# Optimization experiments

Hardware: AMD Instinct MI355X
Metric: run time of the kernel (lower is better)

## Reference

```python
"""One inference step of a 2-layer hybrid decoder trunk with parallel head groups
(RWKV-7 | GLA | Gated DeltaNet | Mamba-2 SSD) in every layer, a squared-ReLU MLP
channel mixer, pre-RMSNorm with adaLN shift/scale/gate conditioning, and a final RMSNorm.

Inputs:
  x_prompt (BATCH, SEQ, D_MODEL), x_sample (DEC_BATCH, DEC_SEQ, D_MODEL)
  state_rwkv_shift (DEPTH, DEC_BATCH, RWKV_COLS)            last projected RWKV row (token shift)
  state_rwkv_wkv   (DEPTH, DEC_BATCH, NH, HEAD_DIM, HEAD_DIM) RWKV-7 state [v, k]
  state_gla        (DEPTH, DEC_BATCH, NH, HEAD_DIM, HEAD_DIM) GLA state [k, v]
  state_dn_conv    (DEPTH, DEC_BATCH, DN_CONV-1, 3*GROUP_WIDTH) last raw q/k/v rows
  state_dn         (DEPTH, DEC_BATCH, NH, HEAD_DIM, HEAD_DIM) gated-delta state [k, v]
  state_ssm_conv   (DEPTH, DEC_BATCH, SSM_CONV-1, SSM_XBC)    last raw x/B/C rows
  state_ssm        (DEPTH, DEC_BATCH, NH, HEAD_DIM, SSM_STATE) SSD state [p, n]
  c_prompt (BATCH, D_MODEL), c_sample (DEC_BATCH, D_MODEL), then weights (leading DEPTH axis).
Output tuple:
  (y_prompt (BATCH,SEQ,D_MODEL), y_sample (DEC_BATCH,DEC_SEQ,D_MODEL),
   7 prompt states in the layouts above with DEC_BATCH -> BATCH
   (p_shift, p_wkv, p_gla, p_dn_conv, p_dn, p_ssm_conv, p_ssm),
   7 updated sample states in the layouts above
   (s_shift, s_wkv, s_gla, s_dn_conv, s_dn, s_ssm_conv, s_ssm))
"""
import math
import jax, jax.numpy as jnp
from jax import lax

D_MODEL = 1024
BATCH = 8
SEQ = 2048
DEPTH = 2
DEC_BATCH = 128
DEC_SEQ = 8

N_MIXERS = 4
NH = 4
GROUP_WIDTH = D_MODEL // N_MIXERS
HEAD_DIM = GROUP_WIDTH // NH
MIX_WIDTH = N_MIXERS * GROUP_WIDTH
D_FF = 4 * D_MODEL
EPS = 1e-6

RWKV_R_W = 32
RWKV_R_A = 32
RWKV_R_G = 64
RWKV_GN_EPS = 64e-5
GLA_R = 16
GLA_CHUNK = 16
GLA_GATE_NORM = 16.0
DN_CONV = 4
DN_CHUNK = 64
SSM_STATE = 128
SSM_GROUPS = 2
SSM_CONV = 4
SSM_CHUNK = 64
SSM_XBC = GROUP_WIDTH + 2 * SSM_GROUPS * SSM_STATE

RWKV_SIZES = (GROUP_WIDTH, GROUP_WIDTH, GROUP_WIDTH, RWKV_R_W, RWKV_R_A, RWKV_R_G)
GLA_SIZES = (GROUP_WIDTH, GROUP_WIDTH, GROUP_WIDTH, GROUP_WIDTH, GLA_R)
DN_SIZES = (3 * GROUP_WIDTH, GROUP_WIDTH, NH, NH)
SSM_SIZES = (GROUP_WIDTH, SSM_XBC, NH)
RWKV_COLS = sum(RWKV_SIZES)
GLA_COLS = sum(GLA_SIZES)
DN_COLS = sum(DN_SIZES)
SSM_COLS = sum(SSM_SIZES)
IN_SIZES = (RWKV_COLS, GLA_COLS, DN_COLS, SSM_COLS)
P_TOTAL = sum(IN_SIZES)


F32 = jnp.float32


def split_last(x, sizes):
    offs, acc = [], 0
    for s in sizes[:-1]:
        acc += s
        offs.append(acc)
    return jnp.split(x, offs, axis=-1)


def heads(t):
    return t.reshape(t.shape[:-1] + (NH, HEAD_DIM))


def rmsnorm(x, w):
    xf = x.astype(F32)
    return (xf * lax.rsqrt(jnp.mean(xf * xf, -1, keepdims=True) + EPS)).astype(x.dtype) * w


def group_rmsnorm(y, w, n_groups):
    shp = y.shape
    yg = y.reshape(shp[:-1] + (n_groups, shp[-1] // n_groups)).astype(F32)
    yg = yg * lax.rsqrt(jnp.mean(yg * yg, -1, keepdims=True) + EPS)
    return yg.reshape(shp) * w


def l2norm(t):
    return t * lax.rsqrt(jnp.sum(t * t, -1, keepdims=True) + EPS)


def causal_conv(x, prev, w):
    K, T = w.shape[0], x.shape[1]
    xp = jnp.concatenate([prev, x], axis=1)
    y = sum(xp[:, i:i + T] * w[i] for i in range(K))
    return y, xp[:, T:]


def to_chunks(t, C):
    B, T, H = t.shape[:3]
    t = t.reshape((B, T // C, C, H) + t.shape[3:])
    return jnp.moveaxis(t, (1, 3), (0, 2))


def from_chunks(t):
    t = jnp.moveaxis(t, (0, 2), (1, 3))
    return t.reshape((t.shape[0], t.shape[1] * t.shape[2]) + t.shape[3:])


def seg_decay(cum):
    C = cum.shape[-1]
    mask = jnp.tril(jnp.ones((C, C), bool))
    diff = cum[..., :, None] - cum[..., None, :]
    return jnp.where(mask, jnp.exp(jnp.where(mask, diff, 0.0)), 0.0)


def rwkv7_mix(u, shift0, S0, mu, w0, w2, a0, a2, g2, k_k, k_a, r_k, ln_w, ln_b):
    odt = u.dtype
    u = u.astype(F32)
    B, T, _ = u.shape
    u_prev = jnp.concatenate([shift0.astype(F32)[:, None], u[:, :-1]], axis=1)
    xs = u + (u_prev - u) * mu
    r, k, v, xw, xa, xg = split_last(xs, RWKV_SIZES)
    log_w = -jax.nn.softplus(-(w0 + jnp.tanh(xw) @ w2)) - 0.5
    decay = jnp.exp(-jnp.exp(log_w))
    a = jax.nn.sigmoid(a0 + xa @ a2)
    g = jax.nn.sigmoid(xg) @ g2
    kk = l2norm(heads(k * k_k))
    k = k * (1 + (a - 1) * k_a)
    r, k, v, decay, a = (heads(t) for t in (r, k, v, decay, a))

    def step(S, inp):
        r_t, w_t, k_t, v_t, kk_t, a_t = inp
        Skk = jnp.einsum('bhvk,bhk->bhv', S, kk_t)
        S = (S * w_t[:, :, None, :] - Skk[..., None] * (kk_t * a_t)[:, :, None, :]
             + v_t[..., None] * k_t[:, :, None, :])
        return S, jnp.einsum('bhvk,bhk->bhv', S, r_t)

    seq = tuple(jnp.swapaxes(t, 0, 1) for t in (r, decay, k, v, kk, a))
    S, y = lax.scan(step, S0.astype(F32), seq)
    y = jnp.swapaxes(y, 0, 1)
    m = jnp.mean(y, -1, keepdims=True)
    var = jnp.mean(jnp.square(y - m), -1, keepdims=True)
    y = (y - m) * lax.rsqrt(var + RWKV_GN_EPS) * ln_w.reshape(NH, HEAD_DIM) + ln_b.reshape(NH, HEAD_DIM)
    y = y + jnp.sum(r * k * r_k.reshape(NH, HEAD_DIM), -1, keepdims=True) * v
    y = y.reshape(B, T, GROUP_WIDTH) * g
    return y.astype(odt), u[:, -1].astype(odt), S.astype(odt)


def gla_chunked(q, k, v, la, S0):
    C = math.gcd(q.shape[1], GLA_CHUNK)
    q, k, v, la = (to_chunks(t, C) for t in (q, k, v, la))
    b = jnp.cumsum(la, -2)
    last = b[..., -1:, :]
    q_in, k_in, k_out = q * jnp.exp(b), k * jnp.exp(-b), k * jnp.exp(last - b)
    causal = jnp.tril(jnp.ones((C, C), bool))
    A = jnp.where(causal, jnp.einsum('nbhid,nbhjd->nbhij', q_in, k_in), 0.0)
    o_intra = A @ v

    def step(S, inp):
        q_c, k_c, v_c, last_c, o_c = inp
        o = o_c + q_c @ S
        S = S * jnp.exp(last_c)[..., 0, :, None] + jnp.einsum('bhjd,bhjv->bhdv', k_c, v_c)
        return S, o

    S, o = lax.scan(step, S0, (q_in, k_out, v, last, o_intra))
    return from_chunks(o), S


def gla_mix(u, S0, gk_w2, gk_b, norm_w):
    odt = u.dtype
    u = u.astype(F32)
    B, T, _ = u.shape
    q, k, v, g, gl = split_last(u, GLA_SIZES)
    la = jax.nn.log_sigmoid(gl @ gk_w2 + gk_b) / GLA_GATE_NORM
    o, S = gla_chunked(heads(q) * HEAD_DIM ** -0.5, heads(k), heads(v), heads(la), S0.astype(F32))
    o = group_rmsnorm(o.reshape(B, T, GROUP_WIDTH), norm_w, NH) * jax.nn.silu(g)
    return o.astype(odt), S.astype(odt)


def gated_delta_chunked(q, k, v, g, beta, S0):
    C = math.gcd(q.shape[1], DN_CHUNK)
    q, k, v = (to_chunks(t, C) for t in (q, k, v))
    g, beta = to_chunks(g, C), to_chunks(beta, C)
    cum = jnp.cumsum(g, -1)
    L = seg_decay(cum)
    kb = k * beta[..., None]
    eye = jnp.eye(C, dtype=q.dtype)
    strict = jnp.tril(jnp.ones((C, C), bool), -1)
    M = jnp.where(strict, jnp.einsum('nbhid,nbhjd->nbhij', kb, k) * L, 0.0)
    Tm = lax.linalg.triangular_solve(eye + M, jnp.broadcast_to(eye, M.shape),
                                     left_side=True, lower=True, unit_diagonal=True)
    u = Tm @ (v * beta[..., None])
    w = Tm @ (kb * jnp.exp(cum)[..., None])
    A = jnp.einsum('nbhid,nbhjd->nbhij', q, k) * L

    def step(S, inp):
        q_c, k_c, u_c, w_c, A_c, cum_c = inp
        v_new = u_c - w_c @ S
        o = (q_c * jnp.exp(cum_c)[..., None]) @ S + A_c @ v_new
        last = cum_c[..., -1]
        S = (S * jnp.exp(last)[..., None, None]
             + jnp.einsum('bhjd,bhjv->bhdv', k_c * jnp.exp(last[..., None] - cum_c)[..., None], v_new))
        return S, o

    S, o = lax.scan(step, S0, (q, k, u, w, A, cum))
    return from_chunks(o), S


def deltanet_mix(u, conv0, S0, conv_w, A_log, dt_bias, norm_w):
    odt = u.dtype
    u = u.astype(F32)
    B, T, _ = u.shape
    qkv, z, a_in, b_in = split_last(u, DN_SIZES)
    qkv, conv1 = causal_conv(qkv, conv0.astype(F32), conv_w)
    q, k, v = split_last(jax.nn.silu(qkv), (GROUP_WIDTH,) * 3)
    q = l2norm(heads(q)) * HEAD_DIM ** -0.5
    k = l2norm(heads(k))
    beta = jax.nn.sigmoid(b_in)
    g = -jnp.exp(A_log) * jax.nn.softplus(a_in + dt_bias)
    o, S = gated_delta_chunked(q, k, heads(v), g, beta, S0.astype(F32))
    o = group_rmsnorm(o.reshape(B, T, GROUP_WIDTH), norm_w, NH) * jax.nn.silu(z)
    return o.astype(odt), conv1.astype(odt), S.astype(odt)


def ssd_chunked(xdt, la, Bh, Ch, S0):
    C = math.gcd(xdt.shape[1], SSM_CHUNK)
    xdt, Bh, Ch = (to_chunks(t, C) for t in (xdt, Bh, Ch))
    cum = jnp.cumsum(to_chunks(la, C), -1)
    L = seg_decay(cum)
    y_intra = (jnp.einsum('nbhis,nbhjs->nbhij', Ch, Bh) * L) @ xdt

    def step(S, inp):
        x_c, B_c, C_c, cum_c, y_c = inp
        last = cum_c[..., -1]
        y = y_c + jnp.exp(cum_c)[..., None] * jnp.einsum('bhis,bhps->bhip', C_c, S)
        S = (S * jnp.exp(last)[..., None, None]
             + jnp.einsum('bhjp,bhjs->bhps', x_c * jnp.exp(last[..., None] - cum_c)[..., None], B_c))
        return S, y

    S, y = lax.scan(step, S0, (xdt, Bh, Ch, cum, y_intra))
    return from_chunks(y), S


def ssd_mix(u, conv0, S0, conv_w, conv_b, dt_bias, A_log, D_skip, norm_w):
    odt = u.dtype
    u = u.astype(F32)
    B, T, _ = u.shape
    z, xbc, dt_raw = split_last(u, SSM_SIZES)
    xbc, conv1 = causal_conv(xbc, conv0.astype(F32), conv_w)
    xs, Bm, Cm = split_last(jax.nn.silu(xbc + conv_b),
                            (GROUP_WIDTH, SSM_GROUPS * SSM_STATE, SSM_GROUPS * SSM_STATE))
    rep = NH // SSM_GROUPS
    Bh = jnp.repeat(Bm.reshape(B, T, SSM_GROUPS, SSM_STATE), rep, axis=2)
    Ch = jnp.repeat(Cm.reshape(B, T, SSM_GROUPS, SSM_STATE), rep, axis=2)
    dt = jax.nn.softplus(dt_raw + dt_bias)
    la = dt * -jnp.exp(A_log)
    xh = heads(xs)
    y, S = ssd_chunked(xh * dt[..., None], la, Bh, Ch, S0.astype(F32))
    y = y + D_skip[:, None] * xh
    y = group_rmsnorm(y.reshape(B, T, GROUP_WIDTH) * jax.nn.silu(z), norm_w, SSM_GROUPS)
    return y.astype(odt), conv1.astype(odt), S.astype(odt)


def layer(x, c, states, p):
    shift0, wkv0, gla0, dnconv0, dn0, ssmconv0, ssm0 = states
    mod = jnp.einsum('bd,de->be', jax.nn.silu(c), p['ada_w']) + p['ada_b']
    sh1, sc1, gt1, sh2, sc2, gt2 = (m[:, None, :] for m in jnp.split(mod, 6, axis=-1))
    h = rmsnorm(x, p['norm1_w']) * (1 + sc1) + sh1
    u = jnp.einsum('btd,de->bte', h, p['w_in'])
    u_a, u_b, u_c, u_d = split_last(u, IN_SIZES)
    y_a, shift1, wkv1 = rwkv7_mix(u_a, shift0, wkv0, p['rwkv_mu'], p['rwkv_w0'], p['rwkv_w2'],
                                  p['rwkv_a0'], p['rwkv_a2'], p['rwkv_g2'], p['rwkv_k_k'],
                                  p['rwkv_k_a'], p['rwkv_r_k'], p['rwkv_ln_w'], p['rwkv_ln_b'])
    y_b, gla1 = gla_mix(u_b, gla0, p['gla_gk_w2'], p['gla_gk_b'], p['gla_norm_w'])
    y_c, dnconv1, dn1 = deltanet_mix(u_c, dnconv0, dn0, p['dn_conv_w'], p['dn_A_log'],
                                     p['dn_dt_bias'], p['dn_norm_w'])
    y_d, ssmconv1, ssm1 = ssd_mix(u_d, ssmconv0, ssm0, p['ssm_conv_w'], p['ssm_conv_b'],
                                  p['ssm_dt_bias'], p['ssm_A_log'], p['ssm_D'], p['ssm_norm_w'])
    y = jnp.concatenate([y_a, y_b, y_c, y_d], -1) @ p['w_out']
    x = x + gt1 * y
    h = rmsnorm(x, p['norm2_w']) * (1 + sc2) + sh2
    f = jnp.square(jax.nn.relu(h @ p['w_up'])) @ p['w_down']
    x = x + gt2 * f
    return x, (shift1, wkv1, gla1, dnconv1, dn1, ssmconv1, ssm1)


def trunk(x, c, states, P, final_norm_w):
    new = []
    for l in range(DEPTH):
        x, s = layer(x, c, tuple(st[l] for st in states), {n: w[l] for n, w in P.items()})
        new.append(s)
    y = rmsnorm(x, final_norm_w)
    return y, tuple(jnp.stack([s[i] for s in new]) for i in range(len(states)))


def setup_inputs(seed: int = 0) -> dict:
    key = jax.random.key(seed)
    ks = iter(jax.random.split(key, 64))
    def nrm(shape, s=1.0):
        return s * jax.random.normal(next(ks), shape, F32)
    def unif(shape, lo, hi):
        return jax.random.uniform(next(ks), shape, F32, lo, hi)
    L, GW = DEPTH, GROUP_WIDTH
    dn_dt = jnp.exp(unif((L, NH), math.log(1e-3), math.log(1e-1)))
    ssm_dt = jnp.exp(unif((L, NH), math.log(1e-3), math.log(1e-1)))
    inp = {}
    inp['x_prompt'] = nrm((BATCH, SEQ, D_MODEL))
    inp['x_sample'] = nrm((DEC_BATCH, DEC_SEQ, D_MODEL))
    inp['state_rwkv_shift'] = nrm((L, DEC_BATCH, RWKV_COLS))
    inp['state_rwkv_wkv'] = nrm((L, DEC_BATCH, NH, HEAD_DIM, HEAD_DIM), 0.1)
    inp['state_gla'] = nrm((L, DEC_BATCH, NH, HEAD_DIM, HEAD_DIM), 0.1)
    inp['state_dn_conv'] = nrm((L, DEC_BATCH, DN_CONV - 1, 3 * GW))
    inp['state_dn'] = nrm((L, DEC_BATCH, NH, HEAD_DIM, HEAD_DIM), 0.1)
    inp['state_ssm_conv'] = nrm((L, DEC_BATCH, SSM_CONV - 1, SSM_XBC))
    inp['state_ssm'] = nrm((L, DEC_BATCH, NH, HEAD_DIM, SSM_STATE), 0.1)
    inp['c_prompt'] = nrm((BATCH, D_MODEL))
    inp['c_sample'] = nrm((DEC_BATCH, D_MODEL))
    inp['ada_w'] = nrm((L, D_MODEL, 6 * D_MODEL), 0.3 * D_MODEL ** -0.5)
    inp['ada_b'] = nrm((L, 6 * D_MODEL), 0.02)
    inp['norm1_w'] = 1.0 + nrm((L, D_MODEL), 0.02)
    inp['norm2_w'] = 1.0 + nrm((L, D_MODEL), 0.02)
    inp['w_in'] = nrm((L, D_MODEL, P_TOTAL), D_MODEL ** -0.5)
    inp['w_out'] = nrm((L, MIX_WIDTH, D_MODEL), MIX_WIDTH ** -0.5)
    inp['w_up'] = nrm((L, D_MODEL, D_FF), D_MODEL ** -0.5)
    inp['w_down'] = nrm((L, D_FF, D_MODEL), D_FF ** -0.5)
    inp['rwkv_mu'] = unif((L, RWKV_COLS), 0.0, 1.0)
    inp['rwkv_w0'] = nrm((L, GW), 0.5)
    inp['rwkv_w2'] = nrm((L, RWKV_R_W, GW), 0.5 * RWKV_R_W ** -0.5)
    inp['rwkv_a0'] = nrm((L, GW), 0.1)
    inp['rwkv_a2'] = nrm((L, RWKV_R_A, GW), RWKV_R_A ** -0.5)
    inp['rwkv_g2'] = nrm((L, RWKV_R_G, GW), RWKV_R_G ** -0.5)
    inp['rwkv_k_k'] = 0.85 + nrm((L, GW), 0.05)
    inp['rwkv_k_a'] = 1.0 + nrm((L, GW), 0.05)
    inp['rwkv_r_k'] = nrm((L, GW), 0.1)
    inp['rwkv_ln_w'] = 1.0 + nrm((L, GW), 0.02)
    inp['rwkv_ln_b'] = nrm((L, GW), 0.01)
    inp['gla_gk_w2'] = nrm((L, GLA_R, GW), GLA_R ** -0.5)
    inp['gla_gk_b'] = nrm((L, GW), 0.5)
    inp['gla_norm_w'] = 1.0 + nrm((L, GW), 0.02)
    inp['dn_conv_w'] = nrm((L, DN_CONV, 3 * GW), 0.5)
    inp['dn_A_log'] = jnp.log(unif((L, NH), 1.0, 16.0))
    inp['dn_dt_bias'] = dn_dt + jnp.log(-jnp.expm1(-dn_dt))
    inp['dn_norm_w'] = 1.0 + nrm((L, GW), 0.02)
    inp['ssm_conv_w'] = nrm((L, SSM_CONV, SSM_XBC), 0.5)
    inp['ssm_conv_b'] = nrm((L, SSM_XBC), 0.01)
    inp['ssm_dt_bias'] = ssm_dt + jnp.log(-jnp.expm1(-ssm_dt))
    inp['ssm_A_log'] = jnp.log(unif((L, NH), 1.0, 16.0))
    inp['ssm_D'] = 1.0 + nrm((L, NH), 0.1)
    inp['ssm_norm_w'] = 1.0 + nrm((L, GW), 0.02)
    inp['final_norm_w'] = 1.0 + nrm((D_MODEL,), 0.02)
    return inp


def reference(x_prompt, x_sample, state_rwkv_shift, state_rwkv_wkv, state_gla, state_dn_conv,
              state_dn, state_ssm_conv, state_ssm, c_prompt, c_sample,
              ada_w, ada_b, norm1_w, norm2_w, w_in, w_out, w_up, w_down,
              rwkv_mu, rwkv_w0, rwkv_w2, rwkv_a0, rwkv_a2, rwkv_g2, rwkv_k_k, rwkv_k_a, rwkv_r_k,
              rwkv_ln_w, rwkv_ln_b, gla_gk_w2, gla_gk_b, gla_norm_w,
              dn_conv_w, dn_A_log, dn_dt_bias, dn_norm_w,
              ssm_conv_w, ssm_conv_b, ssm_dt_bias, ssm_A_log, ssm_D, ssm_norm_w, final_norm_w):
    P = dict(ada_w=ada_w, ada_b=ada_b, norm1_w=norm1_w, norm2_w=norm2_w, w_in=w_in, w_out=w_out,
             w_up=w_up, w_down=w_down, rwkv_mu=rwkv_mu, rwkv_w0=rwkv_w0, rwkv_w2=rwkv_w2,
             rwkv_a0=rwkv_a0, rwkv_a2=rwkv_a2, rwkv_g2=rwkv_g2, rwkv_k_k=rwkv_k_k, rwkv_k_a=rwkv_k_a,
             rwkv_r_k=rwkv_r_k, rwkv_ln_w=rwkv_ln_w, rwkv_ln_b=rwkv_ln_b, gla_gk_w2=gla_gk_w2,
             gla_gk_b=gla_gk_b, gla_norm_w=gla_norm_w, dn_conv_w=dn_conv_w, dn_A_log=dn_A_log,
             dn_dt_bias=dn_dt_bias, dn_norm_w=dn_norm_w, ssm_conv_w=ssm_conv_w, ssm_conv_b=ssm_conv_b,
             ssm_dt_bias=ssm_dt_bias, ssm_A_log=ssm_A_log, ssm_D=ssm_D, ssm_norm_w=ssm_norm_w)
    sample_states = (state_rwkv_shift, state_rwkv_wkv, state_gla, state_dn_conv,
                     state_dn, state_ssm_conv, state_ssm)
    prompt_states = tuple(jnp.zeros((DEPTH, x_prompt.shape[0]) + s.shape[2:], x_prompt.dtype)
                          for s in sample_states)
    y_prompt, ps = trunk(x_prompt, c_prompt, prompt_states, P, final_norm_w)
    y_sample, ss = trunk(x_sample, c_sample, sample_states, P, final_norm_w)
    p_shift, p_wkv, p_gla, p_dn_conv, p_dn, p_ssm_conv, p_ssm = ps
    s_shift, s_wkv, s_gla, s_dn_conv, s_dn, s_ssm_conv, s_ssm = ss
    return (y_prompt, y_sample, p_shift, p_wkv, p_gla, p_dn_conv, p_dn, p_ssm_conv, p_ssm,
            s_shift, s_wkv, s_gla, s_dn_conv, s_dn, s_ssm_conv, s_ssm)
```

## Files before the change

### kernel.hip

```cpp
#include <hip/hip_runtime.h>
#include <hip/hip_cooperative_groups.h>
#include <cstdio>
#include <cstdint>
namespace cg = cooperative_groups;

namespace pg8 {
#define PG8_LAS __attribute__((address_space(3)))
typedef unsigned short bf16_t;
typedef short bf16x8 __attribute__((ext_vector_type(8)));
typedef float f32x4 __attribute__((ext_vector_type(4)));
typedef unsigned u32x4 __attribute__((ext_vector_type(4)));
constexpr int BM = 256, BK = 64, HALF = 128, HTB = HALF * BK * 2, STAGE_BYTES = 8 * HTB, NXCD = 8, WGM = 8;

__host__ __device__ __forceinline__ int lds_byte(int r, int c) { const int st = (r >> 4) * 2 + (c >> 5), rr = r & 15, cc = c & 31, ob = rr * 64 + cc * 2; return st * 1024 + (ob ^ (((ob >> 9) & 1) << 5)); }
__host__ __device__ __forceinline__ void stage_rc(int b, int& R, int& C) { const int st = b / 1024, sb = b % 1024, swz = sb ^ (((sb >> 9) & 1) << 5); R = (st >> 1) * 16 + swz / 64; C = (st & 1) * 32 + (swz % 64) / 2; }
__host__ __device__ __forceinline__ int perm32(int rho) { const int n = rho >> 4, i = rho & 15; return 8 * (i >> 2) + 4 * n + (i & 3); }

struct Unit { int pm, pn, pk; };
struct Gemm { const bf16_t* A; const bf16_t* Bt; int M, N, K, ld; };

struct StaticOrder {
    int nM, nN, nK, ntile, nwg, G, c;
    __host__ __device__ void init(int M, int N, int nK_, int G_, int c_) { nM = M / BM; nN = N / BM; nK = nK_; ntile = nM * nN; nwg = ntile * nK; G = G_; c = c_; }
    __host__ __device__ bool next(int i, Unit& u) const {
        const long L = (long)i * G + c; if (L >= nwg) return false;
        int wgid = (int)L; { const int q = nwg / NXCD, r = nwg % NXCD, xcd = wgid % NXCD, off = wgid / NXCD; wgid = (xcd < r ? xcd * (q + 1) : r * (q + 1) + (xcd - r) * q) + off; }
        u.pk = wgid / ntile; wgid -= u.pk * ntile;
        const int nig = WGM * nN, gid = wgid / nig, fm = gid * WGM, gsz = (nM - fm) < WGM ? (nM - fm) : WGM;
        u.pm = fm + ((wgid % nig) % gsz); u.pn = (wgid % nig) / gsz; return true;
    }
    __device__ __forceinline__ void a_ready(const Unit&) const {}
    __device__ __forceinline__ void done(const Unit&) const {}
};
__device__ __forceinline__ unsigned cvt_pk_bf16(float lo, float hi) { unsigned r; asm volatile("v_cvt_pk_bf16_f32 %0, %1, %2" : "=v"(r) : "v"(lo), "v"(hi)); return r; }

template <int ACT  > struct EpiBf16 {
    static constexpr bool PERM = true, AFTER_DRAIN = false;
    bf16_t* O; int ldc;
    __device__ __forceinline__ void operator()(const f32x4 (&acc)[2][2][4][2], const Unit& u, int wr, int wc, int fr, int fq) const {
        const int row0 = u.pm * BM + wr * 64 + fr, col0 = u.pn * BM + wc * 32 + 8 * fq;
#pragma unroll
        for (int ai = 0; ai < 2; ++ai)
#pragma unroll
            for (int m = 0; m < 4; ++m) { bf16_t* rowp = O + (size_t)(row0 + ai * HALF + m * 16) * ldc + col0;
#pragma unroll
                for (int bj = 0; bj < 2; ++bj) { f32x4 v0 = acc[ai][bj][m][0], v1 = acc[ai][bj][m][1];
                    if (ACT == 2) {
#pragma unroll
                        for (int j = 0; j < 4; ++j) { float a = fmaxf(v0[j], 0.f), b = fmaxf(v1[j], 0.f); v0[j] = a * a; v1[j] = b * b; } }
                    u32x4 w; w.x = cvt_pk_bf16(v0[0], v0[1]); w.y = cvt_pk_bf16(v0[2], v0[3]); w.z = cvt_pk_bf16(v1[0], v1[1]); w.w = cvt_pk_bf16(v1[2], v1[3]);
                    *(u32x4*)(rowp + bj * HALF) = w; } }
    }
};
template <bool SRCF32> struct EpiRes {
    static constexpr bool PERM = true, AFTER_DRAIN = false;
    const float* srcF; bf16_t* X; const float* gate;
    __device__ __forceinline__ void operator()(const f32x4 (&acc)[2][2][4][2], const Unit& u, int wr, int wc, int fr, int fq) const {
        const int row0 = u.pm * BM + wr * 64 + fr, col0 = u.pn * BM + wc * 32 + 8 * fq;
#pragma unroll
        for (int ai = 0; ai < 2; ++ai)
#pragma unroll
            for (int m = 0; m < 4; ++m) { const int row = row0 + ai * HALF + m * 16;
                const int cond = row < 16384 ? (row >> 11) : 8 + ((row - 16384) >> 3);
                const float* g = gate + (size_t)cond * 6144; bf16_t* d = X + (size_t)row * 1024;
#pragma unroll
                for (int bj = 0; bj < 2; ++bj) { const int c = col0 + bj * HALF; const f32x4 g0 = *(const f32x4*)(g + c), g1 = *(const f32x4*)(g + c + 4);
                    f32x4 x0, x1;
                    if (SRCF32) { const float* s = srcF + (size_t)row * 1024 + c; x0 = *(const f32x4*)s; x1 = *(const f32x4*)(s + 4); }
                    else { const u32x4 w = *(const u32x4*)(d + c);
                        x0 = (f32x4){__builtin_bit_cast(float, w.x << 16), __builtin_bit_cast(float, w.x & 0xffff0000u), __builtin_bit_cast(float, w.y << 16), __builtin_bit_cast(float, w.y & 0xffff0000u)};
                        x1 = (f32x4){__builtin_bit_cast(float, w.z << 16), __builtin_bit_cast(float, w.z & 0xffff0000u), __builtin_bit_cast(float, w.w << 16), __builtin_bit_cast(float, w.w & 0xffff0000u)}; }
                    x0 += g0 * acc[ai][bj][m][0]; x1 += g1 * acc[ai][bj][m][1];
                    u32x4 o; o.x = cvt_pk_bf16(x0[0], x0[1]); o.y = cvt_pk_bf16(x0[2], x0[3]); o.z = cvt_pk_bf16(x1[0], x1[1]); o.w = cvt_pk_bf16(x1[2], x1[3]);
                    *(u32x4*)(d + c) = o; } }
    }
};

struct SampleSplitOrder {
    int G, c;
    __device__ bool next(int i, Unit& u) const { const int L = i * G + c; if (L >= 64) return false; u.pk = L & 3; const int t = L >> 2; u.pm = 64 + (t >> 2); u.pn = t & 3; return true; }
    __device__ __forceinline__ void a_ready(const Unit&) const {}
    __device__ __forceinline__ void done(const Unit&) const {}
};
struct EpiPart {
    static constexpr bool PERM = true, AFTER_DRAIN = false;
    float* P;
    __device__ __forceinline__ void operator()(const f32x4 (&acc)[2][2][4][2], const Unit& u, int wr, int wc, int fr, int fq) const {
        const int row0 = (u.pm - 64) * BM + wr * 64 + fr, col0 = u.pn * BM + wc * 32 + 8 * fq;
#pragma unroll
        for (int ai = 0; ai < 2; ++ai)
#pragma unroll
            for (int m = 0; m < 4; ++m) { float* d = P + ((size_t)u.pk * 1024 + row0 + ai * HALF + m * 16) * 1024 + col0;
#pragma unroll
                for (int bj = 0; bj < 2; ++bj) { *(f32x4*)(d + bj * HALF) = acc[ai][bj][m][0]; *(f32x4*)(d + bj * HALF + 4) = acc[ai][bj][m][1]; } }
    }
};

struct SampleTilesOrder {
    int Gs, cs, nN;
    __device__ bool next(int i, Unit& u) const { if (cs < 0) return false; const int L = i * Gs + cs; if (L >= 4 * nN) return false; u.pk = 0; u.pm = 64 + L / nN; u.pn = L % nN; return true; }
    __device__ __forceinline__ void a_ready(const Unit&) const {}
    __device__ __forceinline__ void done(const Unit&) const {}
};

template <class Epi, class Sched, bool ALIGN_EPI = false, bool SP2 = false>
__device__ __forceinline__ void gemm_phase(PG8_LAS unsigned char* lds, const Gemm g, const Sched& S, const Epi& E) {
    int tid_ = threadIdx.x; asm volatile("" : "+v"(tid_));
    const int tid = tid_, wid = __builtin_amdgcn_readfirstlane(tid >> 6), lane = tid & 63, wr = wid >> 2, wc = wid & 3, fr = lane & 15, fq = lane >> 4;
    const int K = g.ld, nt = g.K / BK; const size_t kspl = (size_t)g.K * 2;
    unsigned voffA[2], voffB[2];
#pragma unroll
    for (int i = 0; i < 2; ++i) { int R, C; stage_rc(tid * 16 + i * 8192, R, C); const int Rb = Epi::PERM ? ((R & ~31) + perm32(R & 31)) : R;
        voffA[i] = (unsigned)(R * K + C) * 2u; voffB[i] = (unsigned)(Rb * K + C) * 2u; }
    const size_t kstep = (size_t)(BK * 2);
    const size_t hstep = (size_t)HALF * K * 2;
    const size_t tstep = 2 * hstep;
    const unsigned ldsw = (unsigned)wid * 1024u;
    const int aoff = lds_byte(wr * 64 + fr, fq * 8), boff = lds_byte(wc * 32 + fr, fq * 8);
#define PG8_SA(b, h) (((b) * 2 + (h)) * HTB)
#define PG8_SB(b, h) ((4 + (b) * 2 + (h)) * HTB)
#define PG8_STAGE(bufoff, gbase, voff) do { _Pragma("unroll") for (int _i = 0; _i < 2; ++_i) \
        __builtin_amdgcn_global_load_lds((const unsigned*)((const char*)(gbase) + (voff)[_i]), (PG8_LAS unsigned*)(lds + (bufoff) + ldsw + _i * 8192), 16, 0, 0); } while (0)
#define PG8_LDA(dst, b, h) do { _Pragma("unroll") for (int m = 0; m < 4; ++m) _Pragma("unroll") for (int k = 0; k < 2; ++k) dst[m][k] = *(const PG8_LAS bf16x8*)(lds + PG8_SA(b, h) + aoff + m * 2048 + k * 1024); } while (0)
#define PG8_LDB(dst, b, h) do { _Pragma("unroll") for (int n = 0; n < 2; ++n) _Pragma("unroll") for (int k = 0; k < 2; ++k) dst[n][k] = *(const PG8_LAS bf16x8*)(lds + PG8_SB(b, h) + boff + n * 2048 + k * 1024); } while (0)
#define PG8_MMA(ai, bj, At, Bt) do { __builtin_amdgcn_s_setprio(1); _Pragma("unroll") for (int m = 0; m < 4; ++m) _Pragma("unroll") for (int n = 0; n < 2; ++n) _Pragma("unroll") for (int k = 0; k < 2; ++k) \
        acc[ai][bj][m][n] = __builtin_amdgcn_mfma_f32_16x16x32_bf16(Bt[n][k], At[m][k], acc[ai][bj][m][n], 0, 0, 0); __builtin_amdgcn_s_setprio(0); } while (0)
#define PG8_WAIT_V(n) asm volatile("s_waitcnt vmcnt(" #n ")" ::: "memory")
#define PG8_WAIT_L(n) asm volatile("s_waitcnt lgkmcnt(" #n ")" ::: "memory")
#define PG8_BAR __builtin_amdgcn_s_barrier()
#define PG8_SCHED __builtin_amdgcn_sched_barrier(0)
    Unit cur, nxt; int ui = 0;
    if (!S.next(0, cur)) return;
    f32x4 acc[2][2][4][2];
#pragma unroll
    for (int a = 0; a < 2; ++a)
#pragma unroll
        for (int b = 0; b < 2; ++b)
#pragma unroll
            for (int m = 0; m < 4; ++m)
#pragma unroll
                for (int n = 0; n < 2; ++n) acc[a][b][m][n] = (f32x4){0.f, 0.f, 0.f, 0.f};
    bf16x8 At[4][2], B0[2][2], B1[2][2];
    const char* cA = (const char*)g.A + (size_t)cur.pm * tstep + (size_t)cur.pk * kspl; const char* cB = (const char*)g.Bt + (size_t)cur.pn * tstep + (size_t)cur.pk * kspl;
    S.a_ready(cur);
    if constexpr (SP2) {
        PG8_STAGE(PG8_SB(0, 0), cB, voffB); PG8_STAGE(PG8_SB(0, 1), cB + hstep, voffB); PG8_STAGE(PG8_SA(0, 0), cA, voffA); PG8_STAGE(PG8_SA(0, 1), cA + hstep, voffA);
        if (wr == 1) PG8_BAR;
        PG8_WAIT_V(2); PG8_BAR;
        PG8_STAGE(PG8_SB(1, 0), cB + kstep, voffB); PG8_STAGE(PG8_SA(1, 0), cA + kstep, voffA); PG8_STAGE(PG8_SB(1, 1), cB + hstep + kstep, voffB);
        PG8_WAIT_V(6); PG8_BAR;
    } else {
        PG8_STAGE(PG8_SB(0, 0), cB, voffB); PG8_STAGE(PG8_SA(0, 0), cA, voffA); PG8_STAGE(PG8_SB(0, 1), cB + hstep, voffB); PG8_STAGE(PG8_SA(0, 1), cA + hstep, voffA);
        if (wr == 1) PG8_BAR;
        PG8_WAIT_V(4); PG8_BAR;
        PG8_STAGE(PG8_SB(1, 0), cB + kstep, voffB); PG8_STAGE(PG8_SA(1, 0), cA + kstep, voffA); PG8_STAGE(PG8_SB(1, 1), cB + hstep + kstep, voffB);
        PG8_WAIT_V(6); PG8_BAR;
    }
    for (;;) {
        const bool has_next = S.next(ui + 1, nxt);
        const char* nA = has_next ? (const char*)g.A + (size_t)nxt.pm * tstep + (size_t)nxt.pk * kspl : cA; const char* nB = has_next ? (const char*)g.Bt + (size_t)nxt.pn * tstep + (size_t)nxt.pk * kspl : cB;
        for (int t = 0; t < nt; t += 2) {
            const bool last = (t == nt - 2);
            const char* a1 = cA + (size_t)(t + 1) * kstep;
            const char* a2 = last ? nA : cA + (size_t)(t + 2) * kstep; const char* b2 = last ? nB : cB + (size_t)(t + 2) * kstep;
            const char* a3 = a2 + kstep; const char* b3 = b2 + kstep;
            if (last && has_next) S.a_ready(nxt);
            if constexpr (SP2) {
            PG8_LDB(B0, 0, 0); PG8_LDB(B1, 0, 1); PG8_SCHED; PG8_LDA(At, 0, 0); PG8_STAGE(PG8_SA(1, 1), a1 + hstep, voffA);
            PG8_WAIT_V(8); PG8_WAIT_L(0); PG8_BAR; PG8_MMA(0, 0, At, B0); PG8_MMA(0, 1, At, B1); PG8_BAR; PG8_SCHED;
            PG8_LDA(At, 0, 1); PG8_STAGE(PG8_SB(0, 0), b2, voffB); PG8_STAGE(PG8_SB(0, 1), b2 + hstep, voffB); PG8_STAGE(PG8_SA(0, 0), a2, voffA);
            PG8_WAIT_V(8); PG8_WAIT_L(0); PG8_BAR; PG8_MMA(1, 0, At, B0); PG8_MMA(1, 1, At, B1); PG8_BAR; PG8_SCHED;
            PG8_LDB(B0, 1, 0); PG8_LDB(B1, 1, 1); PG8_SCHED; PG8_LDA(At, 1, 0); PG8_STAGE(PG8_SA(0, 1), a2 + hstep, voffA);
            PG8_WAIT_V(8); PG8_WAIT_L(0); PG8_BAR; PG8_MMA(0, 0, At, B0); PG8_MMA(0, 1, At, B1); PG8_BAR; PG8_SCHED;
            PG8_LDA(At, 1, 1); PG8_STAGE(PG8_SB(1, 0), b3, voffB); PG8_STAGE(PG8_SB(1, 1), b3 + hstep, voffB); PG8_STAGE(PG8_SA(1, 0), a3, voffA);
            PG8_WAIT_V(8); PG8_WAIT_L(0); PG8_BAR; PG8_MMA(1, 0, At, B0); PG8_MMA(1, 1, At, B1); PG8_BAR; PG8_SCHED;
            } else {
            PG8_LDB(B0, 0, 0); PG8_SCHED; PG8_LDA(At, 0, 0); PG8_STAGE(PG8_SA(1, 1), a1 + hstep, voffA);
            PG8_WAIT_L(8); PG8_BAR; PG8_WAIT_L(0); PG8_MMA(0, 0, At, B0); PG8_BAR; PG8_SCHED;
            PG8_LDB(B1, 0, 1); PG8_STAGE(PG8_SB(0, 0), b2, voffB);
            PG8_BAR; PG8_WAIT_L(0); PG8_MMA(0, 1, At, B1); PG8_BAR;
            PG8_LDA(At, 0, 1); PG8_STAGE(PG8_SA(0, 0), a2, voffA);
            PG8_BAR; PG8_WAIT_L(0); PG8_MMA(1, 0, At, B0); PG8_BAR; PG8_SCHED;
            PG8_STAGE(PG8_SB(0, 1), b2 + hstep, voffB);
            PG8_WAIT_V(6); PG8_BAR; PG8_MMA(1, 1, At, B1); PG8_BAR;
            PG8_LDB(B0, 1, 0); PG8_SCHED; PG8_LDA(At, 1, 0); PG8_STAGE(PG8_SA(0, 1), a2 + hstep, voffA);
            PG8_WAIT_L(8); PG8_BAR; PG8_WAIT_L(0); PG8_MMA(0, 0, At, B0); PG8_BAR; PG8_SCHED;
            PG8_LDB(B1, 1, 1); PG8_STAGE(PG8_SB(1, 0), b3, voffB);
            PG8_BAR; PG8_WAIT_L(0); PG8_MMA(0, 1, At, B1); PG8_BAR;
            PG8_LDA(At, 1, 1); PG8_STAGE(PG8_SA(1, 0), a3, voffA);
            PG8_BAR; PG8_WAIT_L(0); PG8_MMA(1, 0, At, B0); PG8_BAR; PG8_SCHED;
            PG8_STAGE(PG8_SB(1, 1), b3 + hstep, voffB);
            PG8_WAIT_V(6); PG8_BAR; PG8_MMA(1, 1, At, B1); PG8_BAR;
            }
        }
        if constexpr (ALIGN_EPI) { if (wr == 0) PG8_BAR; }
        if constexpr (!Epi::AFTER_DRAIN) { E(acc, cur, wr, wc, fr, fq); S.done(cur); }
        if (!has_next) break;
#pragma unroll
        for (int a = 0; a < 2; ++a)
#pragma unroll
            for (int b = 0; b < 2; ++b)
#pragma unroll
                for (int m = 0; m < 4; ++m)
#pragma unroll
                    for (int n = 0; n < 2; ++n) acc[a][b][m][n] = (f32x4){0.f, 0.f, 0.f, 0.f};
        cur = nxt; cA = nA; cB = nB; ++ui;
        if constexpr (ALIGN_EPI) { if (wr == 1) PG8_BAR; }
    }
    PG8_WAIT_V(0);
    if constexpr (!ALIGN_EPI) { if (wr == 0) PG8_BAR; }
    PG8_BAR;
    if constexpr (Epi::AFTER_DRAIN) { E.fused(acc, cur, wr, wc, fr, fq, lds, wid, lane); S.done(cur); }
#undef PG8_SA
#undef PG8_SB
#undef PG8_STAGE
#undef PG8_LDA
#undef PG8_LDB
#undef PG8_MMA
#undef PG8_WAIT_V
#undef PG8_WAIT_L
#undef PG8_BAR
#undef PG8_SCHED
}
}

typedef unsigned short bf16;
#define LAS __attribute__((address_space(3)))
typedef float f32x4 __attribute__((ext_vector_type(4)));
constexpr int DM = 1024, TP = 2048, BP = 8, BS = 128, TS = 8, MP = BP * TP, MS = BS * TS, MROWS = MP + MS, UP = 4096, PT = 3996, DFF = 4096;
constexpr int CA = 0, CB = 896, CC = 1936, CD = 2968;
constexpr int NTHR = 512, NWAVES = 8;
constexpr int LDS_BYTES = 135168;
constexpr size_t MiB = 1u << 20;
constexpr size_t WS_BAR = 59 * MiB + 512 * 1024;
constexpr size_t WS_WTIN = 0, WS_WTOUT = 16 * MiB, WS_WTUP = 20 * MiB, WS_WTDN = 36 * MiB, WS_MOD = 52 * MiB, WS_AUX = 59 * MiB, WS_H = 60 * MiB, WS_U = 94 * MiB, WS_PART = 230 * MiB, WS_X16 = 246 * MiB, WS_END = 280 * MiB;
static_assert(WS_MOD + (size_t)2 * 136 * 6144 * 4 <= WS_AUX && WS_AUX + (size_t)MROWS * 4 * 4 <= WS_H && WS_H + (size_t)MROWS * DM * 2 <= WS_U && WS_U + (size_t)MROWS * UP * 2 <= WS_PART, "ws map");
constexpr size_t O_PSHIFT = (size_t)MROWS * DM, O_PWKV = O_PSHIFT + 2 * 8 * 896, O_PGLA = O_PWKV + 2 * 8 * 4 * 4096, O_PDNC = O_PGLA + 2 * 8 * 4 * 4096, O_PDN = O_PDNC + 2 * 8 * 3 * 768,
                 O_PSSC = O_PDN + 2 * 8 * 4 * 4096, O_PSSM = O_PSSC + 2 * 8 * 3 * 768, O_SSHIFT = O_PSSM + 2 * 8 * 4 * 8192, O_SWKV = O_SSHIFT + 2 * 128 * 896, O_SGLA = O_SWKV + (size_t)2 * 128 * 4 * 4096,
                 O_SDNC = O_SGLA + (size_t)2 * 128 * 4 * 4096, O_SDN = O_SDNC + 2 * 128 * 3 * 768, O_SSSC = O_SDN + (size_t)2 * 128 * 4 * 4096, O_SSSM = O_SSSC + 2 * 128 * 3 * 768, O_TOTAL = O_SSSM + (size_t)2 * 128 * 4 * 8192;

#define GASP __attribute__((address_space(1)))
template <class T> __device__ __forceinline__ T* as_global(T* q) { return (T*)(GASP T*)(unsigned long long)q; }
struct KP {
    struct In { const float* v[44]; __device__ __forceinline__ const float* operator[](int i) const { return as_global(v[i]); } } in;
    struct Out { float* v; __device__ __forceinline__ operator float*() const { return as_global(v); } } out;
    struct Ws { unsigned char* v; __device__ __forceinline__ operator unsigned char*() const { return as_global(v); } } ws;
};

__device__ __forceinline__ int otid() { int t = threadIdx.x; asm volatile("" : "+v"(t)); return t; }
__device__ __forceinline__ float bf2f(bf16 h) { return __builtin_bit_cast(float, (unsigned)h << 16); }
__device__ __forceinline__ unsigned f2bf(float f) { unsigned u = __builtin_bit_cast(unsigned, f); return (u + 0x7fffu + ((u >> 16) & 1u)) >> 16; }
__device__ __forceinline__ unsigned pk2(float lo, float hi) { unsigned r; asm("v_cvt_pk_bf16_f32 %0, %1, %2" : "=v"(r) : "v"(lo), "v"(hi)); return r; }
typedef short bf16x8v __attribute__((ext_vector_type(8)));
__device__ __forceinline__ uint4 pack8f(const float* s) { uint4 v; v.x = pk2(s[0], s[1]); v.y = pk2(s[2], s[3]); v.z = pk2(s[4], s[5]); v.w = pk2(s[6], s[7]); return v; }
template <int CTRL> __device__ __forceinline__ float dppf(float x) { return __builtin_bit_cast(float, __builtin_amdgcn_mov_dpp(__builtin_bit_cast(int, x), CTRL, 0xf, 0xf, true)); }
__device__ __forceinline__ float red16(float v) { v += dppf<0xB1>(v); v += dppf<0x4E>(v); v += dppf<0x141>(v); v += dppf<0x128>(v); return v; }
__device__ __forceinline__ float wave_sum(float v) { v = red16(v); v += __shfl_xor(v, 16); v += __shfl_xor(v, 32); return v; }
__device__ __forceinline__ float sigmoidf_(float x) { return __builtin_amdgcn_rcpf(1.f + __expf(-x)); }
__device__ __forceinline__ float siluf_(float x) { return x * __builtin_amdgcn_rcpf(1.f + __expf(-x)); }
__device__ __forceinline__ float softplusf_(float x) { return fmaxf(x, 0.f) + __logf(1.f + __expf(-fabsf(x))); }
__device__ __forceinline__ float tanhf_(float x) { return 1.f - 2.f * __builtin_amdgcn_rcpf(__expf(2.f * x) + 1.f); }

__device__ __forceinline__ void transpose_item(const float* W, int K, int N, bf16* WT, float* scr, int item, int nblk, int lane) {
    const int kb = item / nblk, nb = item % nblk, k0 = 64 * kb, n0 = 32 * nb;
    const int kr = lane >> 3, c4 = (lane & 7) * 4; const bool ok = n0 + c4 < N;
    f32x4 v[8];
#pragma unroll
    for (int i = 0; i < 8; ++i) v[i] = ok ? *(const f32x4*)(W + (size_t)(k0 + i * 8 + kr) * N + n0 + c4) : (f32x4){0.f, 0.f, 0.f, 0.f};
#pragma unroll
    for (int i = 0; i < 8; ++i) { float* d = scr + (i * 8 + kr) * 33 + c4; d[0] = v[i][0]; d[1] = v[i][1]; d[2] = v[i][2]; d[3] = v[i][3]; }
    __builtin_amdgcn_s_waitcnt(0); __builtin_amdgcn_wave_barrier();
    const int c = lane & 7;
#pragma unroll
    for (int j = 0; j < 4; ++j) { const int nn = (lane >> 3) + 8 * j; const float* s = scr + (8 * c) * 33 + nn;
        uint4 o; o.x = pk2(s[0 * 33], s[1 * 33]); o.y = pk2(s[2 * 33], s[3 * 33]); o.z = pk2(s[4 * 33], s[5 * 33]); o.w = pk2(s[6 * 33], s[7 * 33]);
        *(uint4*)(WT + (size_t)(n0 + nn) * K + k0 + 8 * c) = o; }
    __builtin_amdgcn_s_waitcnt(0); __builtin_amdgcn_wave_barrier();
}

__device__ __forceinline__ void phase_p0(const KP& p, float* sm) {
    const int tid = otid(), lane = tid & 63, wv = tid >> 6, G = gridDim.x;
    { bf16* AS = (bf16*)sm; const int nt = wv & 3, mh = wv >> 2, n = lane & 15, fq = lane >> 4;
      for (int u = blockIdx.x; u < 2 * 96; u += G) {
        const int l = u / 96, n0 = (u % 96) * 64 + nt * 16 + n;
        const float* W = p.in[11] + (size_t)l * DM * 6144 + n0;
        f32x4 acc[5];
#pragma unroll
        for (int m = 0; m < 5; ++m) acc[m] = (f32x4){0.f, 0.f, 0.f, 0.f};
        float wb[2][8];
#pragma unroll
        for (int ks = 0; ks < 2; ++ks)
#pragma unroll
            for (int j = 0; j < 8; ++j) wb[ks][j] = W[(size_t)(ks * 32 + fq * 8 + j) * 6144];
        for (int kc = 0; kc < DM; kc += 64) {
            __syncthreads();
            for (int i = tid; i < 144 * 32; i += NTHR) { const int r = i >> 5, k = (i & 31) * 2;
                float c0 = 0.f, c1 = 0.f;
                if (r < 8) { const float2 c = *(const float2*)(p.in[9] + (size_t)r * DM + kc + k); c0 = siluf_(c.x); c1 = siluf_(c.y); }
                else if (r < 136) { const float2 c = *(const float2*)(p.in[10] + (size_t)(r - 8) * DM + kc + k); c0 = siluf_(c.x); c1 = siluf_(c.y); }
                *(unsigned*)(AS + r * 72 + k) = pk2(c0, c1); }
            __syncthreads();
            bf16x8v B[2];
#pragma unroll
            for (int ks = 0; ks < 2; ++ks) { const uint4 t = pack8f(wb[ks]); B[ks] = __builtin_bit_cast(bf16x8v, t); }
            if (kc + 64 < DM) {
#pragma unroll
                for (int ks = 0; ks < 2; ++ks)
#pragma unroll
                    for (int j = 0; j < 8; ++j) wb[ks][j] = W[(size_t)(kc + 64 + ks * 32 + fq * 8 + j) * 6144]; }
#pragma unroll
            for (int ks = 0; ks < 2; ++ks)
#pragma unroll
                for (int m = 0; m < 5; ++m) { const int mt = mh * 5 + m; if (mt < 9) { const bf16x8v A = *(const bf16x8v*)(AS + (mt * 16 + n) * 72 + ks * 32 + fq * 8);
                    acc[m] = __builtin_amdgcn_mfma_f32_16x16x32_bf16(A, B[ks], acc[m], 0, 0, 0); } }
        }
        const float bias = p.in[12][(size_t)l * 6144 + n0];
        float* M = (float*)(p.ws + WS_MOD) + (size_t)l * 136 * 6144 + n0;
#pragma unroll
        for (int m = 0; m < 5; ++m) { const int mt = mh * 5 + m;
#pragma unroll
            for (int i = 0; i < 4; ++i) { const int row = mt * 16 + fq * 4 + i; if (mt < 9 && row < 136) M[(size_t)row * 6144] = acc[m][i] + bias; } }
      }
      __syncthreads(); }
    const int gw = blockIdx.x * NWAVES + wv, NGW = G * NWAVES;
    float* scr = sm + wv * (64 * 33);
    constexpr int I_IN = 16 * 128, I_OUT = 16 * 32, I_UP = 16 * 128, I_DN = 64 * 32, I_L = I_IN + I_OUT + I_UP + I_DN;
    for (int it = gw; it < 2 * I_L; it += NGW) {
        const int l = it / I_L; int r = it % I_L;
        if (r < I_IN) { transpose_item(p.in[15] + (size_t)l * DM * PT, DM, PT, (bf16*)(p.ws + WS_WTIN) + (size_t)l * UP * DM, scr, r, 128, lane); continue; } r -= I_IN;
        if (r < I_OUT) { transpose_item(p.in[16] + (size_t)l * DM * DM, DM, DM, (bf16*)(p.ws + WS_WTOUT) + (size_t)l * DM * DM, scr, r, 32, lane); continue; } r -= I_OUT;
        if (r < I_UP) { transpose_item(p.in[17] + (size_t)l * DM * DFF, DM, DFF, (bf16*)(p.ws + WS_WTUP) + (size_t)l * DFF * DM, scr, r, 128, lane); continue; } r -= I_UP;
        transpose_item(p.in[18] + (size_t)l * DFF * DM, DFF, DM, (bf16*)(p.ws + WS_WTDN) + (size_t)l * DM * DFF, scr, r, 32, lane);
    }
    __syncthreads();
}

__device__ __forceinline__ void load_xrow(f32x4 (&v)[4], const float* xf, const bf16* x16, int lane) {
    if (xf) {
#pragma unroll
        for (int j = 0; j < 4; ++j) v[j] = *(const f32x4*)(xf + lane * 4 + 256 * j); }
    else {
#pragma unroll
        for (int j = 0; j < 4; ++j) { const uint2 w = *(const uint2*)(x16 + lane * 4 + 256 * j);
            v[j] = (f32x4){__builtin_bit_cast(float, w.x << 16), __builtin_bit_cast(float, w.x & 0xffff0000u), __builtin_bit_cast(float, w.y << 16), __builtin_bit_cast(float, w.y & 0xffff0000u)}; } }
}
__device__ __forceinline__ void phase_norm(const KP& p, const float* xPf, const float* xSf, const float* nw, const float* modl, int sh_off, int sc_off, int gate_off) {
    const int tid = otid(), lane = tid & 63, wv = tid >> 6; const int gw = blockIdx.x * NWAVES + wv, NGW = gridDim.x * NWAVES;
    bf16* H = (bf16*)(p.ws + WS_H); bf16* X16 = (bf16*)(p.ws + WS_X16);
    f32x4 v[4], vn[4];
#define NRM_LOAD(dst, row) load_xrow(dst, (row) < MP ? (xPf ? xPf + (size_t)(row) * DM : nullptr) : (xSf ? xSf + (size_t)((row) - MP) * DM : nullptr), X16 + (size_t)(row) * DM, lane)
    if (gw < MROWS) NRM_LOAD(v, gw);
    for (int row = gw; row < MROWS; row += NGW) {
        if (row + NGW < MROWS) NRM_LOAD(vn, row + NGW);
        const int cond = row < MP ? (row >> 11) : 8 + ((row - MP) >> 3);
        const float* md = modl + (size_t)cond * 6144;
        if (row >= MP && gate_off != -1) {
            const float* P = (const float*)(p.ws + WS_PART) + (size_t)(row - MP) * DM; bf16* xo_ = X16 + (size_t)row * DM;
#pragma unroll
            for (int j = 0; j < 4; ++j) { const int c = lane * 4 + 256 * j; const f32x4 g = *(const f32x4*)(md + gate_off + c);
                const f32x4 sp = (*(const f32x4*)(P + c) + *(const f32x4*)(P + (size_t)1024 * DM + c)) + (*(const f32x4*)(P + (size_t)2048 * DM + c) + *(const f32x4*)(P + (size_t)3072 * DM + c));
                v[j] += g * sp; uint2 o; o.x = pk2(v[j][0], v[j][1]); o.y = pk2(v[j][2], v[j][3]); *(uint2*)(xo_ + c) = o; } }
        float ss = 0.f;
#pragma unroll
        for (int j = 0; j < 4; ++j) ss += v[j][0] * v[j][0] + v[j][1] * v[j][1] + v[j][2] * v[j][2] + v[j][3] * v[j][3];
        const float rs = rsqrtf(wave_sum(ss) * (1.f / DM) + 1e-6f);
#pragma unroll
        for (int j = 0; j < 4; ++j) { const int c = lane * 4 + 256 * j; const f32x4 w = *(const f32x4*)(nw + c), sc = *(const f32x4*)(md + sc_off + c), sh = *(const f32x4*)(md + sh_off + c);
            const f32x4 h = v[j] * rs * w * (sc + 1.f) + sh;
            uint2 o; o.x = pk2(h[0], h[1]); o.y = pk2(h[2], h[3]); *(uint2*)(H + (size_t)row * DM + c) = o; }
#pragma unroll
        for (int j = 0; j < 4; ++j) v[j] = vn[j];
    }
#undef NRM_LOAD
}
__device__ __forceinline__ void phase_final(const KP& p) {
    const int tid = otid(), lane = tid & 63, wv = tid >> 6; const int gw = blockIdx.x * NWAVES + wv, NGW = gridDim.x * NWAVES;
    const float* nw = p.in[43]; const bf16* X16 = (const bf16*)(p.ws + WS_X16);
    f32x4 v[4], vn[4];
    if (gw < MROWS) load_xrow(v, nullptr, X16 + (size_t)gw * DM, lane);
    for (int row = gw; row < MROWS; row += NGW) {
        float* x = p.out + (size_t)row * DM;
        if (row + NGW < MROWS) load_xrow(vn, nullptr, X16 + (size_t)(row + NGW) * DM, lane);
        if (row >= MP) { const float* P = (const float*)(p.ws + WS_PART) + (size_t)(row - MP) * DM; const float* md = (const float*)(p.ws + WS_MOD) + ((size_t)136 + 8 + ((row - MP) >> 3)) * 6144 + 5120;
#pragma unroll
            for (int j = 0; j < 4; ++j) { const int c = lane * 4 + 256 * j; const f32x4 g = *(const f32x4*)(md + c);
                const f32x4 sp = (*(const f32x4*)(P + c) + *(const f32x4*)(P + (size_t)1024 * DM + c)) + (*(const f32x4*)(P + (size_t)2048 * DM + c) + *(const f32x4*)(P + (size_t)3072 * DM + c));
                v[j] += g * sp; } }
        float ss = 0.f;
#pragma unroll
        for (int j = 0; j < 4; ++j) ss += v[j][0] * v[j][0] + v[j][1] * v[j][1] + v[j][2] * v[j][2] + v[j][3] * v[j][3];
        const float rs = rsqrtf(wave_sum(ss) * (1.f / DM) + 1e-6f);
#pragma unroll
        for (int j = 0; j < 4; ++j) { const int c = lane * 4 + 256 * j; *(f32x4*)(x + c) = v[j] * rs * *(const f32x4*)(nw + c); }
#pragma unroll
        for (int j = 0; j < 4; ++j) v[j] = vn[j];
    }
}

typedef float f32x2 __attribute__((ext_vector_type(2)));
constexpr int VST = 320, SL_VEC = 0, SL_VROW = 16 * VST, SL_PART = SL_VROW + 16 * 64, SL_SCAL = SL_PART + 16 * 16, SL_SIZE = SL_SCAL + 16 * 8;
static_assert(4 * SL_SIZE * 4 <= 131072, "scan LDS ring");
struct Item { int tr, b, h, half, T, NB, row0; };
struct V8 { f32x4 a, b; };
__device__ __forceinline__ V8 ld8(const float* q) { V8 v; v.a = *(const f32x4*)q; v.b = *(const f32x4*)(q + 4); return v; }
__device__ __forceinline__ float dot8(const V8& s, const V8& x) { const f32x4 t = s.a * x.a + s.b * x.b; return (t[0] + t[1]) + (t[2] + t[3]); }
__device__ __forceinline__ f32x2 dot8x2(const V8& s, const f32x4& p0, const f32x4& p1, const f32x4& p2, const f32x4& p3) {
    f32x2 a = (f32x2){s.a[0], s.a[0]} * (f32x2){p0[0], p0[1]}; f32x2 b = (f32x2){s.a[1], s.a[1]} * (f32x2){p0[2], p0[3]};
    a += (f32x2){s.a[2], s.a[2]} * (f32x2){p1[0], p1[1]}; b += (f32x2){s.a[3], s.a[3]} * (f32x2){p1[2], p1[3]};
    a += (f32x2){s.b[0], s.b[0]} * (f32x2){p2[0], p2[1]}; b += (f32x2){s.b[1], s.b[1]} * (f32x2){p2[2], p2[3]};
    a += (f32x2){s.b[2], s.b[2]} * (f32x2){p3[0], p3[1]}; b += (f32x2){s.b[3], s.b[3]} * (f32x2){p3[2], p3[3]};
    return a + b; }
__device__ __forceinline__ float red8(float v) { v += dppf<0xB1>(v); v += dppf<0x4E>(v); v += dppf<0x141>(v); return v; }
__device__ __forceinline__ float ldu(const bf16* U, int row, int col, int T) { row = row < T ? row : T - 1; return bf2f(U[(size_t)row * UP + col]); }
__device__ __forceinline__ void unpack8(const uint4 v, float (&o)[8]) {
    o[0] = __builtin_bit_cast(float, v.x << 16); o[1] = __builtin_bit_cast(float, v.x & 0xffff0000u); o[2] = __builtin_bit_cast(float, v.y << 16); o[3] = __builtin_bit_cast(float, v.y & 0xffff0000u);
    o[4] = __builtin_bit_cast(float, v.z << 16); o[5] = __builtin_bit_cast(float, v.z & 0xffff0000u); o[6] = __builtin_bit_cast(float, v.w << 16); o[7] = __builtin_bit_cast(float, v.w & 0xffff0000u); }
#define YKEEP2(tt, ya, yb) do { if ((tt) == sub) { yk0 = (ya); yk1 = (yb); } } while (0)
#define YSTORE2(bb) do { const int g0 = 16 * (bb) + sub; if (g0 < T) { Y[(size_t)g0 * DM + irow] = (bf16)f2bf(yk0); Y[(size_t)g0 * DM + irow + 16] = (bf16)f2bf(yk1); } } while (0)
__device__ __forceinline__ f32x2 dot4x2(const f32x4& s, const f32x4& p0, const f32x4& p1) {
    f32x2 a = (f32x2){s[0], s[0]} * (f32x2){p0[0], p0[1]}; f32x2 b = (f32x2){s[1], s[1]} * (f32x2){p0[2], p0[3]};
    a += (f32x2){s[2], s[2]} * (f32x2){p1[0], p1[1]}; b += (f32x2){s[3], s[3]} * (f32x2){p1[2], p1[3]};
    return a + b; }
__device__ __forceinline__ void red16x4(float x0, float x1, float x2, float x3, bool p0, bool p1, float& r0, float& r1, float& r2, float& r3) {
    float k0 = p0 ? x2 : x0, k1 = p0 ? x3 : x1; const float t0 = p0 ? x0 : x2, t1 = p0 ? x1 : x3;
    k0 += dppf<0xB1>(t0); k1 += dppf<0xB1>(t1);
    float m = p1 ? k1 : k0; const float u = p1 ? k0 : k1;
    m += dppf<0x4E>(u); m += dppf<0x124>(m); m += dppf<0x128>(m);
    r0 = dppf<0x00>(m); r2 = dppf<0x55>(m); r1 = dppf<0xAA>(m); r3 = dppf<0xFF>(m);
}
__device__ __forceinline__ void red16x2(float xa, float xb, bool p0, float& ra, float& rb) {
    float k = p0 ? xb : xa; const float t = p0 ? xa : xb;
    k += dppf<0xB1>(t); k += dppf<0x4E>(k); k += dppf<0x124>(k); k += dppf<0x128>(k);
    ra = dppf<0x00>(k); rb = dppf<0x55>(k);
}
__device__ __forceinline__ float dot4(const f32x4& s, const f32x4& x) { const f32x4 t = s * x; return (t[0] + t[1]) + (t[2] + t[3]); }
#define TICK_BAR() do { asm volatile("s_waitcnt lgkmcnt(0)" ::: "memory"); __builtin_amdgcn_s_barrier(); asm volatile("" ::: "memory"); } while (0)
__device__ __forceinline__ void scan_rwkv(const KP& p, int l, const Item& it, float* sm) {
    const int tid = otid(), lane = tid & 63, wv = tid >> 6, T = it.T, NBAT = (T + 15) >> 4;
    const bool scanner = wv < 4;
    const bf16* U = (const bf16*)(p.ws + WS_U) + (size_t)it.row0 * UP;
    const float* sh0 = it.tr ? p.in[2] + ((size_t)l * BS + it.b) * 896 : nullptr;
    const int rp = (tid & 255) >> 4, sub = tid & 15, nh = it.tr ? 2 : 1; const bool lp0 = (tid & 1) != 0, lp1 = (tid & 2) != 0; int irow = it.half * 32 + rp;
    bf16* Y = (bf16*)(p.ws + WS_H) + (size_t)it.row0 * DM + 0 * 256 + it.h * 64;
    float* sbase_o = p.out + (it.tr ? O_SWKV : O_PWKV) + (((size_t)l * it.NB + it.b) * 4 + it.h) * 4096 + sub * 4;
    const float* sbase_i = p.in[3] + (((size_t)l * BS + it.b) * 4 + it.h) * 4096 + sub * 4;
    f32x4 S0 = {0.f, 0.f, 0.f, 0.f}, S1 = S0, Q0 = S0, Q1 = S0;
    if (it.tr) { const float* q = sbase_i + ((wv >> 2) * 32 + rp) * 64; Q0 = *(const f32x4*)q; Q1 = *(const f32x4*)(q + 16 * 64); }
    float yk0 = 0.f, yk1 = 0.f;
    const int pj = wv & 3, n = lane & 15, fq = lane >> 4, c = pj * 16 + n, hc = it.h * 64 + c;
    const float* mu = p.in[19] + l * 896;
    bf16x8v Bw, Ba; float muw[8], mua[8];
#pragma unroll
    for (int j = 0; j < 8; ++j) { Bw[j] = (short)f2bf(p.in[21][((size_t)l * 32 + fq * 8 + j) * 256 + hc]); Ba[j] = (short)f2bf(p.in[23][((size_t)l * 32 + fq * 8 + j) * 256 + hc]);
        muw[j] = mu[768 + fq * 8 + j]; mua[j] = mu[800 + fq * 8 + j]; }
    const float w0c = p.in[20][l * 256 + hc], a0c = p.in[22][l * 256 + hc], kkc = p.in[25][l * 256 + hc], kac = p.in[26][l * 256 + hc], rkc = p.in[27][l * 256 + hc];
    const float mur = mu[hc], muk = mu[256 + hc], muv = mu[512 + hc];
    struct RwRaw { uint4 wc, wp, ac, ap; float rr[5], rk[5], rv[5]; } cur;
#define RW_LOAD(R, bb) do { const int ta = 16 * (bb) + n;              \
        { const int tc_ = ta < T ? ta : T - 1; const bf16* q = U + (size_t)tc_ * UP + 768 + fq * 8; R.wc = *(const uint4*)q; R.ac = *(const uint4*)(q + 32); \
          if (tc_ > 0) { R.wp = *(const uint4*)(q - UP); R.ap = *(const uint4*)(q + 32 - UP); } \
          else if (sh0) { R.wp = pack8f(sh0 + 768 + fq * 8); R.ap = pack8f(sh0 + 800 + fq * 8); } else { R.wp = (uint4){0u, 0u, 0u, 0u}; R.ap = R.wp; } } \
        _Pragma("unroll") for (int i = 0; i < 5; ++i) { const int g = 16 * (bb) + fq * 4 - 1 + i; \
            if (g >= 0) { R.rr[i] = ldu(U, g, hc, T); R.rk[i] = ldu(U, g, 256 + hc, T); R.rv[i] = ldu(U, g, 512 + hc, T); } \
            else if (sh0) { R.rr[i] = sh0[hc]; R.rk[i] = sh0[256 + hc]; R.rv[i] = sh0[512 + hc]; } else { R.rr[i] = R.rk[i] = R.rv[i] = 0.f; } } } while (0)
    if (!scanner) RW_LOAD(cur, 0);
    for (int k = 0; k < NBAT + 2; ++k) {
        if (scanner || it.tr) {
            const int b = k - 2;
            if (b >= 0 && b < NBAT) {
                const float* SL = sm + (b & 3) * SL_SIZE; const int ns = (T - 16 * b) < 16 ? (T - 16 * b) : 16;
                { const int hv = wv >> 2;
                if (it.tr) { irow = hv * 32 + rp; S0 = Q0; S1 = Q1; }
#define RW_STEP(tt, q0, q1, w, bb, kp, va, vb, sc) do { const f32x2 da = dot4x2(S0, q0, q1), db = dot4x2(S1, q0, q1); \
                    float a1, a2, b1, b2; red16x4(da.x, da.y, db.x, db.y, lp0, lp1, a1, a2, b1, b2); \
                    const float ca = sc[0] * a1, cb = sc[0] * b1;                                       \
                    const float ya = a2 - ca * sc[1] + va * sc[2], yb = b2 - cb * sc[1] + vb * sc[2]; \
                    S0 = S0 * w + (kp * va - bb * ca); S1 = S1 * w + (kp * vb - bb * cb); YKEEP2(tt, ya, yb); } while (0)
                for (int tt = 0; tt < ns; tt += 2) {
                    const float* V0 = SL + SL_VEC + tt * VST + sub * 4; const float* V1 = V0 + VST; const float* P0 = V0 + sub * 4; const float* P1 = P0 + VST;
                    const f32x4 a0 = *(const f32x4*)P0, a1_ = *(const f32x4*)(P0 + 4), w0 = *(const f32x4*)(V0 + 128), bb0 = *(const f32x4*)(V0 + 192), kp0 = *(const f32x4*)(V0 + 256);
                    const float va0 = SL[SL_VROW + tt * 64 + irow], vb0 = SL[SL_VROW + tt * 64 + irow + 16]; const f32x4 sc0 = *(const f32x4*)(SL + SL_SCAL + tt * 8);
                    const f32x4 e0 = *(const f32x4*)P1, e1 = *(const f32x4*)(P1 + 4), w1 = *(const f32x4*)(V1 + 128), bb1 = *(const f32x4*)(V1 + 192), kp1 = *(const f32x4*)(V1 + 256);
                    const float va1 = SL[SL_VROW + (tt + 1) * 64 + irow], vb1 = SL[SL_VROW + (tt + 1) * 64 + irow + 16]; const f32x4 sc1 = *(const f32x4*)(SL + SL_SCAL + (tt + 1) * 8);
                    RW_STEP(tt, a0, a1_, w0, bb0, kp0, va0, vb0, sc0);
                    RW_STEP(tt + 1, e0, e1, w1, bb1, kp1, va1, vb1, sc1);
                }
#undef RW_STEP
                YSTORE2(b);
                if (it.tr) { *(f32x4*)(sbase_o + irow * 64) = S0; *(f32x4*)(sbase_o + (irow + 16) * 64) = S1; }
                }
            }
        }
        if (!scanner) {
            if (k >= 1 && k - 1 < NBAT && lane < 4) {
                const int tt = pj * 4 + lane; float* SL = sm + ((k - 1) & 3) * SL_SIZE; const float* P = SL + SL_PART + tt * 16;
                const f32x4 s = *(const f32x4*)P + *(const f32x4*)(P + 4) + *(const f32x4*)(P + 8) + *(const f32x4*)(P + 12);
                const float rn2 = __builtin_amdgcn_rcpf(s[0] + 1e-6f);
                *(f32x4*)(SL + SL_SCAL + tt * 8) = (f32x4){rn2, s[1], s[2], 0.f};
                const int g = 16 * (k - 1) + tt; if (it.half == 0 && g < T) ((float*)(p.ws + WS_AUX))[((size_t)it.row0 + g) * 4 + it.h] = s[3];
            }
            if (k < NBAT) {
                float xw[8], xa[8], cu[8], pr[8];
                unpack8(cur.wc, cu); unpack8(cur.wp, pr);
#pragma unroll
                for (int j = 0; j < 8; ++j) xw[j] = tanhf_(cu[j] + (pr[j] - cu[j]) * muw[j]);
                unpack8(cur.ac, cu); unpack8(cur.ap, pr);
#pragma unroll
                for (int j = 0; j < 8; ++j) xa[j] = cu[j] + (pr[j] - cu[j]) * mua[j];
                const uint4 Awu = pack8f(xw), Aau = pack8f(xa);
                const bf16x8v Aw = __builtin_bit_cast(bf16x8v, Awu), Aa = __builtin_bit_cast(bf16x8v, Aau);
                const f32x4 z = {0.f, 0.f, 0.f, 0.f};
                const f32x4 dw = __builtin_amdgcn_mfma_f32_16x16x32_bf16(Aw, Bw, z, 0, 0, 0), da = __builtin_amdgcn_mfma_f32_16x16x32_bf16(Aa, Ba, z, 0, 0, 0);
                float xr_[4], xk_[4], xv_[4];
#pragma unroll
                for (int i = 0; i < 4; ++i) { xr_[i] = cur.rr[i + 1] + (cur.rr[i] - cur.rr[i + 1]) * mur; xk_[i] = cur.rk[i + 1] + (cur.rk[i] - cur.rk[i + 1]) * muk; xv_[i] = cur.rv[i + 1] + (cur.rv[i] - cur.rv[i + 1]) * muv; }
                if (k + 1 < NBAT) RW_LOAD(cur, k + 1);
                float* SL = sm + (k & 3) * SL_SIZE;
#pragma unroll
                for (int i = 0; i < 4; ++i) { const int tt = fq * 4 + i;
                    const float w = __expf(-0.6065306597f * sigmoidf_(w0c + dw[i])), a = sigmoidf_(a0c + da[i]);
                    const float kkraw = xk_[i] * kkc, braw = kkraw * a, kp = xk_[i] * (1.f + (a - 1.f) * kac);
                    float* V = SL + SL_VEC + tt * VST + c; *(f32x2*)(V + c) = (f32x2){kkraw, w * xr_[i]}; V[128] = w; V[192] = braw; V[256] = kp; SL[SL_VROW + tt * 64 + c] = xv_[i];
                    float p0, p1, p2, p3; red16x4(kkraw * kkraw, braw * xr_[i], kp * xr_[i], xr_[i] * kp * rkc, lp0, lp1, p0, p1, p2, p3);
                    if (n == 0) *(f32x4*)(SL + SL_PART + tt * 16 + pj * 4) = (f32x4){p0, p1, p2, p3}; }
            }
        }
        TICK_BAR();
    }
#undef RW_LOAD
    if (scanner) { if (!it.tr) { *(f32x4*)(sbase_o + irow * 64) = S0; *(f32x4*)(sbase_o + (irow + 16) * 64) = S1; } }
    else if (it.h == 0 && it.half == 0) { float* so = p.out + (it.tr ? O_SSHIFT : O_PSHIFT) + ((size_t)l * it.NB + it.b) * 896;
        for (int cc = tid - 256; cc < 896; cc += 256) so[cc] = bf2f(U[(size_t)(T - 1) * UP + cc]); }
}

__device__ __forceinline__ void scan_gla(const KP& p, int l, const Item& it, float* sm) {
    const int tid = otid(), lane = tid & 63, wv = tid >> 6, T = it.T, NBAT = (T + 15) >> 4;
    const bool scanner = wv < 4;
    const bf16* U = (const bf16*)(p.ws + WS_U) + (size_t)it.row0 * UP + CB;
    const int rp = (tid & 255) >> 4, sub = tid & 15, nh = it.tr ? 2 : 1; const bool lp0 = (tid & 1) != 0, lp1 = (tid & 2) != 0; int irow = it.half * 32 + rp;
    bf16* Y = (bf16*)(p.ws + WS_H) + (size_t)it.row0 * DM + 1 * 256 + it.h * 64;
    const size_t sbase = (((size_t)l * it.NB + it.b) * 4 + it.h) * 4096;
    f32x4 S0 = {0.f, 0.f, 0.f, 0.f}, S1 = S0, Q0 = S0, Q1 = S0; float* so = p.out + (it.tr ? O_SGLA : O_PGLA) + sbase + (size_t)sub * 4 * 64; const float* si = p.in[4] + sbase + (size_t)sub * 4 * 64;
    if (it.tr) { const int r0 = (wv >> 2) * 32 + rp;
#pragma unroll
        for (int e = 0; e < 4; ++e) { Q0[e] = si[e * 64 + r0]; Q1[e] = si[e * 64 + r0 + 16]; } }
    float yk0 = 0.f, yk1 = 0.f;
    const int pj = wv & 3, n = lane & 15, fq = lane >> 4, c = pj * 16 + n, hc = it.h * 64 + c;
    float gkw[16];
#pragma unroll
    for (int j = 0; j < 16; ++j) gkw[j] = p.in[30][((size_t)l * 16 + j) * 256 + hc];
    const float gkb = p.in[31][l * 256 + hc];
    struct GlRaw { float q_[4], k_[4], v_[4]; uint4 g0[4], g1[4]; } cur;
#define GL_LOAD(R, bb) do { _Pragma("unroll") for (int i = 0; i < 4; ++i) { int g = 16 * (bb) + fq * 4 + i; g = g < T ? g : T - 1; const bf16* q = U + (size_t)g * UP; \
        R.q_[i] = bf2f(q[hc]); R.k_[i] = bf2f(q[256 + hc]); R.v_[i] = bf2f(q[512 + hc]); R.g0[i] = *(const uint4*)(q + 1024); R.g1[i] = *(const uint4*)(q + 1032); } } while (0)
    if (!scanner) GL_LOAD(cur, 0);
    for (int k = 0; k < NBAT + 2; ++k) {
        if (scanner || it.tr) {
            const int b = k - 2;
            if (b >= 0 && b < NBAT) {
                const float* SL = sm + (b & 3) * SL_SIZE; const int ns = (T - 16 * b) < 16 ? (T - 16 * b) : 16;
                { const int hv = wv >> 2;
                if (it.tr) { irow = hv * 32 + rp; S0 = Q0; S1 = Q1; }
#define GL_STEP(tt, dec, kv, qd, va, vb, qk) do { float da, db; red16x2(dot4(S0, qd), dot4(S1, qd), lp0, da, db); const float ya = da + va * qk, yb = db + vb * qk; \
                    S0 = S0 * dec + kv * va; S1 = S1 * dec + kv * vb; YKEEP2(tt, ya, yb); } while (0)
                for (int tt = 0; tt < ns; tt += 2) {
                    const float* V0 = SL + SL_VEC + tt * VST + sub * 4; const float* V1 = V0 + VST;
                    const f32x4 qd0 = *(const f32x4*)(V0 + 128), dec0 = *(const f32x4*)V0, kv0 = *(const f32x4*)(V0 + 64); const float va0 = SL[SL_VROW + tt * 64 + irow], vb0 = SL[SL_VROW + tt * 64 + irow + 16], qk0 = SL[SL_SCAL + tt * 8];
                    const f32x4 qd1 = *(const f32x4*)(V1 + 128), dec1 = *(const f32x4*)V1, kv1 = *(const f32x4*)(V1 + 64); const float va1 = SL[SL_VROW + (tt + 1) * 64 + irow], vb1 = SL[SL_VROW + (tt + 1) * 64 + irow + 16], qk1 = SL[SL_SCAL + (tt + 1) * 8];
                    GL_STEP(tt, dec0, kv0, qd0, va0, vb0, qk0);
                    GL_STEP(tt + 1, dec1, kv1, qd1, va1, vb1, qk1);
                }
#undef GL_STEP
                YSTORE2(b);
                if (it.tr) {
#pragma unroll
                    for (int e = 0; e < 4; ++e) { so[e * 64 + irow] = S0[e]; so[e * 64 + irow + 16] = S1[e]; } }
                }
            }
        }
        if (!scanner) {
            if (k >= 1 && k - 1 < NBAT && lane < 4) { const int tt = pj * 4 + lane; float* SL = sm + ((k - 1) & 3) * SL_SIZE; const float* P = SL + SL_PART + tt * 16;
                SL[SL_SCAL + tt * 8] = P[0] + P[4] + P[8] + P[12]; }
            if (k < NBAT) {
                float x[4], qq[4], kk[4], vv[4];
#pragma unroll
                for (int i = 0; i < 4; ++i) { float gl[8]; x[i] = gkb; unpack8(cur.g0[i], gl);
#pragma unroll
                    for (int j = 0; j < 8; ++j) x[i] += gl[j] * gkw[j];
                    unpack8(cur.g1[i], gl);
#pragma unroll
                    for (int j = 0; j < 8; ++j) x[i] += gl[j] * gkw[8 + j];
                    qq[i] = cur.q_[i] * 0.125f; kk[i] = cur.k_[i]; vv[i] = cur.v_[i]; }
                if (k + 1 < NBAT) GL_LOAD(cur, k + 1);
                float* SL = sm + (k & 3) * SL_SIZE;
#pragma unroll
                for (int i = 0; i < 4; ++i) { const int tt = fq * 4 + i;
                    const float dec = __expf(-softplusf_(-x[i]) * (1.f / 16.f));
                    float* V = SL + SL_VEC + tt * VST + c; V[0] = dec; V[64] = kk[i]; V[128] = qq[i] * dec; SL[SL_VROW + tt * 64 + c] = vv[i];
                    const float p0 = red16(qq[i] * kk[i]);
                    if (n == 0) SL[SL_PART + tt * 16 + pj * 4] = p0; }
            }
        }
        TICK_BAR();
    }
#undef GL_LOAD
    if (scanner && !it.tr) {
#pragma unroll
        for (int e = 0; e < 4; ++e) { so[e * 64 + irow] = S0[e]; so[e * 64 + irow + 16] = S1[e]; } }
}

__device__ __forceinline__ void scan_dn(const KP& p, int l, const Item& it, float* sm) {
    const int tid = otid(), lane = tid & 63, wv = tid >> 6, T = it.T, NBAT = (T + 15) >> 4;
    const bool scanner = wv < 4;
    const bf16* U = (const bf16*)(p.ws + WS_U) + (size_t)it.row0 * UP + CC;
    const float* cv0 = it.tr ? p.in[5] + ((size_t)l * BS + it.b) * 3 * 768 : nullptr;
    const int rp = (tid & 255) >> 4, sub = tid & 15, nh = it.tr ? 2 : 1; const bool lp0 = (tid & 1) != 0, lp1 = (tid & 2) != 0; int irow = it.half * 32 + rp;
    bf16* Y = (bf16*)(p.ws + WS_H) + (size_t)it.row0 * DM + 2 * 256 + it.h * 64;
    const size_t sbase = (((size_t)l * it.NB + it.b) * 4 + it.h) * 4096;
    f32x4 S0 = {0.f, 0.f, 0.f, 0.f}, S1 = S0, Q0 = S0, Q1 = S0; float* so = p.out + (it.tr ? O_SDN : O_PDN) + sbase + (size_t)sub * 4 * 64; const float* si = p.in[6] + sbase + (size_t)sub * 4 * 64;
    if (it.tr) { const int r0 = (wv >> 2) * 32 + rp;
#pragma unroll
        for (int e = 0; e < 4; ++e) { Q0[e] = si[e * 64 + r0]; Q1[e] = si[e * 64 + r0 + 16]; } }
    float yk0 = 0.f, yk1 = 0.f;
    const int pj = wv & 3, n = lane & 15, fq = lane >> 4, c = pj * 16 + n, hc = it.h * 64 + c;
    float cw[3][4];
#pragma unroll
    for (int pt = 0; pt < 3; ++pt)
#pragma unroll
        for (int i = 0; i < 4; ++i) cw[pt][i] = p.in[33][((size_t)l * 4 + i) * 768 + pt * 256 + hc];
    const float nA = -__expf(p.in[34][l * 4 + it.h]), dtb = p.in[35][l * 4 + it.h];
    struct DnRaw { float xin[3][7]; } cur;
#define DN_LOAD(R, bb) do { _Pragma("unroll") for (int pt = 0; pt < 3; ++pt) _Pragma("unroll") for (int i = 0; i < 7; ++i) { const int g = 16 * (bb) + fq * 4 - 3 + i; \
        R.xin[pt][i] = g >= 0 ? ldu(U, g, pt * 256 + hc, T) : (cv0 ? cv0[(3 + g) * 768 + pt * 256 + hc] : 0.f); } } while (0)
    if (!scanner) DN_LOAD(cur, 0);
    for (int k = 0; k < NBAT + 2; ++k) {
        if (scanner || it.tr) {
            const int b = k - 2;
            if (b >= 0 && b < NBAT) {
                const float* SL = sm + (b & 3) * SL_SIZE; const int ns = (T - 16 * b) < 16 ? (T - 16 * b) : 16;
                { const int hv = wv >> 2;
                if (it.tr) { irow = hv * 32 + rp; S0 = Q0; S1 = Q1; }
#define DN_STEP(tt, q0, q1, kv, va, vb, sc, sq) do { const f32x2 da = dot4x2(S0, q0, q1), db = dot4x2(S1, q0, q1);        \
                    float a1, a2, b1, b2; red16x4(da.x, da.y, db.x, db.y, lp0, lp1, a1, a2, b1, b2); \
                    const float na = sc[1] * (va - sc[0] * sc[2] * a1), nb = sc[1] * (vb - sc[0] * sc[2] * b1); \
                    const float ya = sc[0] * sc[3] * a2 + na * sq, yb = sc[0] * sc[3] * b2 + nb * sq; \
                    S0 = S0 * sc[0] + kv * (na * sc[2]); S1 = S1 * sc[0] + kv * (nb * sc[2]); YKEEP2(tt, ya, yb); } while (0)
                for (int tt = 0; tt < ns; tt += 2) {
                    const float* V0 = SL + SL_VEC + tt * VST + sub * 4; const float* V1 = V0 + VST; const float* P0 = V0 + sub * 4; const float* P1 = P0 + VST;
                    const f32x4 a0 = *(const f32x4*)P0, a1_ = *(const f32x4*)(P0 + 4), kv0 = *(const f32x4*)(V0 + 128);
                    const float va0 = SL[SL_VROW + tt * 64 + irow], vb0 = SL[SL_VROW + tt * 64 + irow + 16]; const f32x4 sc0 = *(const f32x4*)(SL + SL_SCAL + tt * 8); const float sq0 = SL[SL_SCAL + tt * 8 + 4];
                    const f32x4 e0 = *(const f32x4*)P1, e1 = *(const f32x4*)(P1 + 4), kv1 = *(const f32x4*)(V1 + 128);
                    const float va1 = SL[SL_VROW + (tt + 1) * 64 + irow], vb1 = SL[SL_VROW + (tt + 1) * 64 + irow + 16]; const f32x4 sc1 = *(const f32x4*)(SL + SL_SCAL + (tt + 1) * 8); const float sq1 = SL[SL_SCAL + (tt + 1) * 8 + 4];
                    DN_STEP(tt, a0, a1_, kv0, va0, vb0, sc0, sq0);
                    DN_STEP(tt + 1, e0, e1, kv1, va1, vb1, sc1, sq1);
                }
#undef DN_STEP
                YSTORE2(b);
                if (it.tr) {
#pragma unroll
                    for (int e = 0; e < 4; ++e) { so[e * 64 + irow] = S0[e]; so[e * 64 + irow + 16] = S1[e]; } }
                }
            }
        }
        if (!scanner) {
            if (k >= 1 && k - 1 < NBAT && lane < 4) { const int tt = pj * 4 + lane; float* SL = sm + ((k - 1) & 3) * SL_SIZE; const float* P = SL + SL_PART + tt * 16;
                const f32x4 s = *(const f32x4*)P + *(const f32x4*)(P + 4) + *(const f32x4*)(P + 8) + *(const f32x4*)(P + 12);
                const float rq8 = rsqrtf(s[0] + 1e-6f) * 0.125f, rk = rsqrtf(s[1] + 1e-6f);
                int g = 16 * (k - 1) + tt; g = g < T ? g : T - 1;
                const float beta = sigmoidf_(bf2f(U[(size_t)g * UP + 1028 + it.h])), eg = __expf(nA * softplusf_(bf2f(U[(size_t)g * UP + 1024 + it.h]) + dtb));
                *(f32x4*)(SL + SL_SCAL + tt * 8) = (f32x4){eg, beta, rk, rq8}; SL[SL_SCAL + tt * 8 + 4] = s[2] * rq8 * rk; }
            if (k < NBAT) {
                float o[3][4];
#pragma unroll
                for (int pt = 0; pt < 3; ++pt)
#pragma unroll
                    for (int i = 0; i < 4; ++i) o[pt][i] = siluf_(cw[pt][0] * cur.xin[pt][i] + cw[pt][1] * cur.xin[pt][i + 1] + cw[pt][2] * cur.xin[pt][i + 2] + cw[pt][3] * cur.xin[pt][i + 3]);
                if (k + 1 < NBAT) DN_LOAD(cur, k + 1);
                float* SL = sm + (k & 3) * SL_SIZE;
#pragma unroll
                for (int i = 0; i < 4; ++i) { const int tt = fq * 4 + i;
                    float* V = SL + SL_VEC + tt * VST + c; *(f32x2*)(V + c) = (f32x2){o[1][i], o[0][i]}; V[128] = o[1][i]; SL[SL_VROW + tt * 64 + c] = o[2][i];
                    const float p0 = red16(o[0][i] * o[0][i]), p1 = red16(o[1][i] * o[1][i]), p2 = red16(o[0][i] * o[1][i]);
                    if (n == 0) *(f32x4*)(SL + SL_PART + tt * 16 + pj * 4) = (f32x4){p0, p1, p2, 0.f}; }
            }
        }
        TICK_BAR();
    }
#undef DN_LOAD
    if (scanner) { if (!it.tr) {
#pragma unroll
        for (int e = 0; e < 4; ++e) { so[e * 64 + irow] = S0[e]; so[e * 64 + irow + 16] = S1[e]; } } }
    else if (it.h == 0 && it.half == 0) { float* so = p.out + (it.tr ? O_SDNC : O_PDNC) + ((size_t)l * it.NB + it.b) * 3 * 768;
        for (int i = tid - 256; i < 3 * 768; i += 256) { const int rr = i / 768, cc = i % 768; so[i] = bf2f(U[(size_t)(T - 3 + rr) * UP + cc]); } }
}

__device__ __forceinline__ void scan_ssd(const KP& p, int l, const Item& it, float* sm) {
    const int tid = otid(), lane = tid & 63, wv = tid >> 6, T = it.T, NBAT = (T + 15) >> 4, grp = it.h >> 1;
    const bool scanner = wv < 4;
    const bf16* U = (const bf16*)(p.ws + WS_U) + (size_t)it.row0 * UP + CD;
    const bf16* UX = U + 256;
    const float* cv0 = it.tr ? p.in[7] + ((size_t)l * BS + it.b) * 3 * 768 : nullptr;
    const int rp = (tid & 255) >> 4, sub = tid & 15, nh = it.tr ? 2 : 1; const bool lp0 = (tid & 1) != 0, lp1 = (tid & 2) != 0; int irow = it.half * 32 + rp;
    bf16* Y = (bf16*)(p.ws + WS_H) + (size_t)it.row0 * DM + 3 * 256 + it.h * 64;
    const size_t sbase = (((size_t)l * it.NB + it.b) * 4 + it.h) * 64 * 128 + sub * 8; float* so = p.out + (it.tr ? O_SSSM : O_PSSM) + sbase; const float* si = p.in[8] + sbase;
    V8 S0, S1; S0.a = (f32x4){0.f, 0.f, 0.f, 0.f}; S0.b = S0.a; S1 = S0;
    V8 Q0 = S0, Q1 = S0;
    if (it.tr) { const int r0 = (wv >> 2) * 32 + rp; Q0 = ld8(si + r0 * 128); Q1 = ld8(si + (r0 + 16) * 128); }
    float yk0 = 0.f, yk1 = 0.f;
    const int pj = wv & 3, n = lane & 15, fq = lane >> 4, c = pj * 16 + n;
    int ch[5]; ch[0] = it.h * 64 + c; ch[1] = 256 + grp * 128 + pj * 32 + n; ch[2] = ch[1] + 16; ch[3] = ch[1] + 256; ch[4] = ch[3] + 16;
    float cw[5][4], cb[5];
#pragma unroll
    for (int q = 0; q < 5; ++q) { cb[q] = p.in[38][(size_t)l * 768 + ch[q]];
#pragma unroll
        for (int i = 0; i < 4; ++i) cw[q][i] = p.in[37][((size_t)l * 4 + i) * 768 + ch[q]]; }
    const float nA = -__expf(p.in[40][l * 4 + it.h]), dtb = p.in[39][l * 4 + it.h], Dh = p.in[41][l * 4 + it.h];
    struct SsRaw { float xin[5][7]; } cur;
#define SS_LOAD(R, bb) do { _Pragma("unroll") for (int q = 0; q < 5; ++q) _Pragma("unroll") for (int i = 0; i < 7; ++i) { const int g = 16 * (bb) + fq * 4 - 3 + i; \
        R.xin[q][i] = g >= 0 ? ldu(UX, g, ch[q], T) : (cv0 ? cv0[(3 + g) * 768 + ch[q]] : 0.f); } } while (0)
    if (!scanner) SS_LOAD(cur, 0);
    for (int k = 0; k < NBAT + 2; ++k) {
        if (scanner || it.tr) {
            const int b = k - 2;
            if (b >= 0 && b < NBAT) {
                const float* SL = sm + (b & 3) * SL_SIZE; const int ns = (T - 16 * b) < 16 ? (T - 16 * b) : 16;
                { const int hv = wv >> 2;
                if (it.tr) { irow = hv * 32 + rp; S0 = Q0; S1 = Q1; }
#define SS_STEP(tt, Bv, Cv, xa, xb, sc) do { float da, db; red16x2(dot8(S0, Cv), dot8(S1, Cv), lp0, da, db); const float ta = xa * sc[1], tb = xb * sc[1];        \
                    const float ya = sc[0] * da + ta * sc[2] + Dh * xa, yb = sc[0] * db + tb * sc[2] + Dh * xb; \
                    S0.a = S0.a * sc[0] + Bv.a * ta; S0.b = S0.b * sc[0] + Bv.b * ta; S1.a = S1.a * sc[0] + Bv.a * tb; S1.b = S1.b * sc[0] + Bv.b * tb; YKEEP2(tt, ya, yb); } while (0)
                for (int tt = 0; tt < ns; tt += 2) {
                    const float* V0 = SL + SL_VEC + tt * VST + sub * 8; const float* V1 = V0 + VST;
                    const V8 C0 = ld8(V0 + 128), B0 = ld8(V0); const float xa0 = SL[SL_VROW + tt * 64 + irow], xb0 = SL[SL_VROW + tt * 64 + irow + 16]; const f32x4 sc0 = *(const f32x4*)(SL + SL_SCAL + tt * 8);
                    const V8 C1 = ld8(V1 + 128), B1 = ld8(V1); const float xa1 = SL[SL_VROW + (tt + 1) * 64 + irow], xb1 = SL[SL_VROW + (tt + 1) * 64 + irow + 16]; const f32x4 sc1 = *(const f32x4*)(SL + SL_SCAL + (tt + 1) * 8);
                    SS_STEP(tt, B0, C0, xa0, xb0, sc0);
                    SS_STEP(tt + 1, B1, C1, xa1, xb1, sc1);
                }
#undef SS_STEP
                YSTORE2(b);
                if (it.tr) { float* o0 = so + irow * 128; float* o1 = so + (irow + 16) * 128; *(f32x4*)o0 = S0.a; *(f32x4*)(o0 + 4) = S0.b; *(f32x4*)o1 = S1.a; *(f32x4*)(o1 + 4) = S1.b; }
                }
            }
        }
        if (!scanner) {
            if (k >= 1 && k - 1 < NBAT && lane < 4) { const int tt = pj * 4 + lane; float* SL = sm + ((k - 1) & 3) * SL_SIZE; const float* P = SL + SL_PART + tt * 16;
                const float bc = P[0] + P[4] + P[8] + P[12];
                int g = 16 * (k - 1) + tt; g = g < T ? g : T - 1;
                const float dt = softplusf_(bf2f(U[(size_t)g * UP + 1024 + it.h]) + dtb);
                *(f32x4*)(SL + SL_SCAL + tt * 8) = (f32x4){__expf(nA * dt), dt, bc, 0.f}; }
            if (k < NBAT) {
                float o[5][4];
#pragma unroll
                for (int q = 0; q < 5; ++q)
#pragma unroll
                    for (int i = 0; i < 4; ++i) o[q][i] = siluf_(cb[q] + cw[q][0] * cur.xin[q][i] + cw[q][1] * cur.xin[q][i + 1] + cw[q][2] * cur.xin[q][i + 2] + cw[q][3] * cur.xin[q][i + 3]);
                if (k + 1 < NBAT) SS_LOAD(cur, k + 1);
                float* SL = sm + (k & 3) * SL_SIZE;
#pragma unroll
                for (int i = 0; i < 4; ++i) { const int tt = fq * 4 + i;
                    float* V = SL + SL_VEC + tt * VST; V[pj * 32 + n] = o[1][i]; V[pj * 32 + 16 + n] = o[2][i]; V[128 + pj * 32 + n] = o[3][i]; V[128 + pj * 32 + 16 + n] = o[4][i]; SL[SL_VROW + tt * 64 + c] = o[0][i];
                    const float p0 = red16(o[1][i] * o[3][i] + o[2][i] * o[4][i]);
                    if (n == 0) SL[SL_PART + tt * 16 + pj * 4] = p0; }
            }
        }
        TICK_BAR();
    }
#undef SS_LOAD
    if (scanner) { if (!it.tr) { float* o0 = so + irow * 128; float* o1 = so + (irow + 16) * 128; *(f32x4*)o0 = S0.a; *(f32x4*)(o0 + 4) = S0.b; *(f32x4*)o1 = S1.a; *(f32x4*)(o1 + 4) = S1.b; } }
    else if (it.h == 0 && it.half == 0) { float* so = p.out + (it.tr ? O_SSSC : O_PSSC) + ((size_t)l * it.NB + it.b) * 3 * 768;
        for (int i = tid - 256; i < 3 * 768; i += 256) { const int rr = i / 768, cc = i % 768; so[i] = bf2f(UX[(size_t)(T - 3 + rr) * UP + cc]); } }
}

__device__ __forceinline__ void run_item(const KP& p, int l, int tr, int idx, float* sm) {
    Item it; it.tr = tr; const int mixer = idx & 3; int r = idx >> 2; if (tr) it.half = 0; else { it.half = r & 1; r >>= 1; } it.h = r & 3; it.b = r >> 2;
    it.T = tr ? TS : TP; it.NB = tr ? BS : BP; it.row0 = tr ? MP + it.b * TS : it.b * TP;
    if (mixer == 0) scan_rwkv(p, l, it, sm); else if (mixer == 1) scan_gla(p, l, it, sm); else if (mixer == 2) scan_dn(p, l, it, sm); else scan_ssd(p, l, it, sm);
    __syncthreads();
}
__device__ __forceinline__ void flag_signal(unsigned* cnt, unsigned n) {
    asm volatile("s_waitcnt vmcnt(0)" ::: "memory"); __syncthreads();
    if (threadIdx.x == 0 && n) { __builtin_amdgcn_fence(__ATOMIC_RELEASE, "agent"); asm volatile("s_waitcnt vmcnt(0)" ::: "memory"); __hip_atomic_fetch_add(cnt, n, __ATOMIC_RELAXED, __HIP_MEMORY_SCOPE_AGENT); }
}
__device__ __forceinline__ void flag_wait(unsigned* cnt, unsigned target) {
    if (threadIdx.x == 0) { unsigned sp = 0; while (__hip_atomic_load(cnt, __ATOMIC_RELAXED, __HIP_MEMORY_SCOPE_AGENT) < target) { __builtin_amdgcn_s_sleep(4); if (++sp > (1u << 22)) break; }
        __builtin_amdgcn_fence(__ATOMIC_ACQUIRE, "agent"); asm volatile("s_waitcnt vmcnt(0)" ::: "memory"); }
    __syncthreads();
}
__device__ __forceinline__ void phase_scan(const KP& p, int l, float* sm) {
    const int G = gridDim.x;
    constexpr int NPI = 4 * BP * 4 * 2, NSI = 4 * BS * 4;
    for (int i = blockIdx.x; i < NPI; i += G) run_item(p, l, 0, i, sm);
    unsigned* q = (unsigned*)(p.ws + WS_BAR) + 4096 + 64 * l;
    flag_wait((unsigned*)(p.ws + WS_BAR) + 4224 + 64 * l, 64u);
    volatile int* slot = (volatile int*)(sm + 4 * SL_SIZE);
    for (;;) {
        if (threadIdx.x == 0) *slot = (int)__hip_atomic_fetch_add(q, 2u, __ATOMIC_RELAXED, __HIP_MEMORY_SCOPE_AGENT);
        __syncthreads();
        const int i0 = *slot;
        __syncthreads();
        if (i0 >= NSI) break;
        run_item(p, l, 1, i0, sm);
        if (i0 + 1 < NSI) run_item(p, l, 1, i0 + 1, sm);
    }
}

__device__ __forceinline__ void ld4bf(const bf16* p, float (&o)[4]) { const uint2 v = *(const uint2*)p; o[0] = __builtin_bit_cast(float, v.x << 16); o[1] = __builtin_bit_cast(float, v.x & 0xffff0000u); o[2] = __builtin_bit_cast(float, v.y << 16); o[3] = __builtin_bit_cast(float, v.y & 0xffff0000u); }
__device__ __forceinline__ void st4bf(bf16* p, const float (&o)[4]) { uint2 v; v.x = pk2(o[0], o[1]); v.y = pk2(o[2], o[3]); *(uint2*)p = v; }
__device__ __forceinline__ void phase_post(const KP& p, int l, float* sm) {
    const int tid = otid(), lane = tid & 63, wv = tid >> 6; const int gw = blockIdx.x * NWAVES + wv, NGW = gridDim.x * NWAVES;
    const bf16* Ub = (const bf16*)(p.ws + WS_U); bf16* Yb = (bf16*)(p.ws + WS_H); const float* auxb = (const float*)(p.ws + WS_AUX);
    const float* mu = p.in[19] + l * 896;
    { const float* g2g = p.in[24] + (size_t)l * 64 * 256;
      for (int i = tid; i < 64 * 256 / 4; i += NTHR) *(f32x4*)(sm + 4 * i) = *(const f32x4*)(g2g + 4 * i);
      __syncthreads(); }
    const float* g2 = sm;
    const int c = lane * 4, hd = lane >> 4;
    const f32x4 lw = *(const f32x4*)(p.in[28] + l * 256 + c), lb = *(const f32x4*)(p.in[29] + l * 256 + c), muv = *(const f32x4*)(mu + 512 + c);
    const f32x4 wgl = *(const f32x4*)(p.in[32] + l * 256 + c), wdn = *(const f32x4*)(p.in[36] + l * 256 + c), wss = *(const f32x4*)(p.in[42] + l * 256 + c);
    const float mug = mu[832 + lane];
    struct PR { float y[4][4], uv[4], pv[4], gg[4], dz[4], sz[4], ug, pg, rkv; } cur, nxt;
#define POST_LOAD(R, row) do { int tr_, b_, t_; if ((row) < MP) { tr_ = 0; b_ = (row) >> 11; t_ = (row) & 2047; } else { tr_ = 1; b_ = ((row) - MP) >> 3; t_ = ((row) - MP) & 7; } \
        const bf16* u_ = Ub + (size_t)(row) * UP; const bf16* y_ = Yb + (size_t)(row) * DM; \
        _Pragma("unroll") for (int m = 0; m < 4; ++m) ld4bf(y_ + 256 * m + c, R.y[m]); \
        ld4bf(u_ + 512 + c, R.uv); ld4bf(u_ + CB + 768 + c, R.gg); ld4bf(u_ + CC + 768 + c, R.dz); ld4bf(u_ + CD + c, R.sz); R.ug = bf2f(u_[832 + lane]); R.rkv = auxb[(size_t)(row) * 4 + hd]; \
        if (t_ > 0) { ld4bf(u_ - UP + 512 + c, R.pv); R.pg = bf2f(u_[832 + lane - UP]); } \
        else if (tr_) { const float* sh0_ = p.in[2] + ((size_t)l * BS + b_) * 896; const f32x4 s_ = *(const f32x4*)(sh0_ + 512 + c); R.pv[0] = s_[0]; R.pv[1] = s_[1]; R.pv[2] = s_[2]; R.pv[3] = s_[3]; R.pg = sh0_[832 + lane]; } \
        else { R.pv[0] = R.pv[1] = R.pv[2] = R.pv[3] = 0.f; R.pg = 0.f; } } while (0)
    if (gw < MROWS) POST_LOAD(cur, gw);
    for (int row = gw; row < MROWS; row += NGW) {
        if (row + NGW < MROWS) POST_LOAD(nxt, row + NGW);
        bf16* y = Yb + (size_t)row * DM;
        { const float m = red16(cur.y[0][0] + cur.y[0][1] + cur.y[0][2] + cur.y[0][3]) * (1.f / 64.f);
          float d[4], vs = 0.f;
#pragma unroll
          for (int e = 0; e < 4; ++e) { d[e] = cur.y[0][e] - m; vs += d[e] * d[e]; }
          const float rs = rsqrtf(red16(vs) * (1.f / 64.f) + 64e-5f);
          const float sg = sigmoidf_(cur.ug + (cur.pg - cur.ug) * mug);
          f32x4 g = {0.f, 0.f, 0.f, 0.f};
#pragma unroll 8
          for (int j = 0; j < 64; ++j) { const float sj = __shfl(sg, j); g += *(const f32x4*)(g2 + j * 256 + c) * sj; }
          float o[4];
#pragma unroll
          for (int e = 0; e < 4; ++e) { const float v = cur.uv[e] + (cur.pv[e] - cur.uv[e]) * muv[e]; o[e] = (d[e] * rs * lw[e] + lb[e] + cur.rkv * v) * g[e]; }
          st4bf(y + c, o); }
        { const float* yv = cur.y[1];
          const float rs = rsqrtf(red16(yv[0] * yv[0] + yv[1] * yv[1] + yv[2] * yv[2] + yv[3] * yv[3]) * (1.f / 64.f) + 1e-6f); float o[4];
#pragma unroll
          for (int e = 0; e < 4; ++e) o[e] = yv[e] * rs * wgl[e] * siluf_(cur.gg[e]);
          st4bf(y + 256 + c, o); }
        { const float* yv = cur.y[2];
          const float rs = rsqrtf(red16(yv[0] * yv[0] + yv[1] * yv[1] + yv[2] * yv[2] + yv[3] * yv[3]) * (1.f / 64.f) + 1e-6f); float o[4];
#pragma unroll
          for (int e = 0; e < 4; ++e) o[e] = yv[e] * rs * wdn[e] * siluf_(cur.dz[e]);
          st4bf(y + 512 + c, o); }
        { float yv[4]; float ss = 0.f;
#pragma unroll
          for (int e = 0; e < 4; ++e) { yv[e] = cur.y[3][e] * siluf_(cur.sz[e]); ss += yv[e] * yv[e]; }
          ss = red16(ss); ss += __shfl_xor(ss, 16);
          const float rs = rsqrtf(ss * (1.f / 128.f) + 1e-6f); float o[4];
#pragma unroll
          for (int e = 0; e < 4; ++e) o[e] = yv[e] * rs * wss[e];
          st4bf(y + 768 + c, o); }
        cur = nxt;
    }
#undef POST_LOAD
}

#define XB_TMO      128
#define XB_XCNT(j)  (256  + 64 * (j))
#define XB_XSUB(j)  (1280 + 64 * (j))
#define XB_XGEN(j)  (2304 + 64 * (j))
#define XB_TOP      3328
#define XB_TOPGEN   3392
#define XCD_BAR_WORDS 3456
#define XB_SPIN_CAP (1u << 18)

__device__ __forceinline__ unsigned xb_ld(unsigned* p)              { return __hip_atomic_load(p, __ATOMIC_RELAXED, __HIP_MEMORY_SCOPE_AGENT); }
__device__ __forceinline__ unsigned xb_add(unsigned* p, unsigned v) { return __hip_atomic_fetch_add(p, v, __ATOMIC_RELAXED, __HIP_MEMORY_SCOPE_AGENT); }
__device__ __forceinline__ unsigned xb_xcc_id() { return (unsigned)__builtin_amdgcn_s_getreg((3 << 11) | 20) & 0xFu; }
#define XB_SPIN(cond, bar) do { unsigned _sp = 0; while (cond) { __builtin_amdgcn_s_sleep(1); \
    if ((++_sp & 255u) == 0u) { if (xb_ld(&(bar)[XB_TMO])) break; if (_sp > XB_SPIN_CAP) { atomicAdd(&(bar)[XB_TMO], 1u); break; } } } } while (0)

struct XcdBarrier {
    unsigned* bar; unsigned x;
    volatile LAS unsigned* st;
};

__device__ __forceinline__ XcdBarrier xcd_barrier_post(unsigned* bar, volatile LAS unsigned* st) {
    XcdBarrier b; b.bar = bar; b.x = xb_xcc_id(); b.st = st;
    if (threadIdx.x == 0) (void)xb_add(&bar[XB_XCNT(b.x)], 1u);
    return b;
}
__device__ __forceinline__ void xcd_barrier_complete(unsigned* bar, unsigned x, unsigned& nloc, unsigned& nx) {
    const unsigned G = gridDim.x * gridDim.y * gridDim.z;
    unsigned sum, cnt, mine, sp = 0u;
    for (;;) {
        sum = 0u; cnt = 0u; mine = 0u;
#pragma unroll
        for (unsigned j = 0; j < 16; ++j) { const unsigned c = xb_ld(&bar[XB_XCNT(j)]); sum += c; cnt += (c > 0u) ? 1u : 0u; mine = (j == x) ? c : mine; }
        if (sum == G) break;
        __builtin_amdgcn_s_sleep(1);
        if ((++sp & 255u) == 0u) { if (xb_ld(&bar[XB_TMO])) break; if (sp > XB_SPIN_CAP) { atomicAdd(&bar[XB_TMO], 1u); break; } }
    }
    nloc = mine > 0u ? mine : 1u; nx = cnt > 0u ? cnt : 1u;
}

__device__ __forceinline__ void xcd_barrier(const XcdBarrier& b) {
    asm volatile("s_waitcnt vmcnt(0)" ::: "memory");
    __syncthreads();
    if (threadIdx.x == 0) {
        unsigned* bar = b.bar;
        __builtin_amdgcn_s_waitcnt(0);
        unsigned nloc = b.st[0], nx = b.st[1];
        if (nloc == 0u) { xcd_barrier_complete(bar, b.x, nloc, nx); b.st[0] = nloc; b.st[1] = nx; }
        const unsigned old = xb_add(&bar[XB_XSUB(b.x)], 1u);
        const unsigned gen = old / nloc;
        if (old + 1u == (gen + 1u) * nloc) {
            __builtin_amdgcn_fence(__ATOMIC_RELEASE, "agent");
            asm volatile("s_waitcnt vmcnt(0)" ::: "memory");
            const unsigned og = xb_add(&bar[XB_TOP], 1u);
            const unsigned tg = og / nx;
            if (og + 1u == (tg + 1u) * nx) xb_add(&bar[XB_TOPGEN], 1u);
            else XB_SPIN(xb_ld(&bar[XB_TOPGEN]) == tg, bar);
            __builtin_amdgcn_fence(__ATOMIC_ACQUIRE, "agent");
            xb_add(&bar[XB_XGEN(b.x)], 1u);
            asm volatile("s_waitcnt vmcnt(0)" ::: "memory");
        } else {
            XB_SPIN(xb_ld(&bar[XB_XGEN(b.x)]) == gen, bar);
            __builtin_amdgcn_fence(__ATOMIC_ACQUIRE, "agent");
            asm volatile("s_waitcnt vmcnt(0)" ::: "memory");
        }
    }
    __syncthreads();
}

__device__ __forceinline__ const void* uni(const void* q) { const unsigned long long v = (unsigned long long)q; const unsigned lo = __builtin_amdgcn_readfirstlane((unsigned)v), hi = __builtin_amdgcn_readfirstlane((unsigned)(v >> 32)); return (const void*)(const GASP char*)(((unsigned long long)hi << 32) | lo); }
__global__ void __launch_bounds__(NTHR, 2) hybrid_fwd(KP kp) {
    extern __shared__ __attribute__((aligned(16))) unsigned char lds[];
    cg::grid_group grid = cg::this_grid();
    KP* lp = (KP*)(lds + 131072);
    if (threadIdx.x == 0) *lp = kp;
    volatile LAS unsigned* xst = (volatile LAS unsigned*)(lds + 131072 + 512);
    if (threadIdx.x < 2) xst[threadIdx.x] = 0u;
    if (blockIdx.x == 0) for (int i = threadIdx.x; i < 4096 + 512; i += NTHR) ((unsigned*)(kp.ws + WS_BAR))[i] = 0u;
    __syncthreads();
    const KP& p = *lp;
    float* sm = (float*)lds;
#define WSB ((unsigned char*)uni(p.ws))
#define OUTB ((float*)uni(p.out))
#define INP(i) ((const float*)uni(p.in[i]))
    phase_p0(p, sm);
    grid.sync();
    const XcdBarrier xbar = xcd_barrier_post((unsigned*)(WSB + WS_BAR), xst);
    for (int l = 0; l < 2; ++l) {
        { const float* modl = (const float*)(WSB + WS_MOD) + (size_t)l * 136 * 6144;
          const float* xP = l == 0 ? INP(0) : nullptr; const float* xS = l == 0 ? INP(1) : nullptr;
          phase_norm(p, xP, xS, INP(13) + l * DM, modl, 0, 1024, l == 0 ? -1 : 5120 - 136 * 6144); }
        xcd_barrier(xbar);
        { unsigned char* ws = WSB; pg8::Gemm g{(const bf16*)(ws + WS_H), (const bf16*)(ws + WS_WTIN) + (size_t)l * UP * DM, MP, UP, DM, DM}; pg8::StaticOrder S; S.init(MP, UP, 1, (int)gridDim.x, (int)blockIdx.x);
          pg8::EpiBf16<0> E{(bf16*)(ws + WS_U), UP}; pg8::gemm_phase<pg8::EpiBf16<0>, pg8::StaticOrder, true, true>((PG8_LAS unsigned char*)lds, g, S, E); }
        xcd_barrier(xbar);
        { unsigned char* ws = WSB; const int G = (int)gridDim.x, bx = (int)blockIdx.x;
          pg8::Gemm g{(const bf16*)(ws + WS_H), (const bf16*)(ws + WS_WTIN) + (size_t)l * UP * DM, MROWS, UP, DM, DM};
          pg8::SampleTilesOrder S{(G + 2) / 4, (bx & 3) == 1 ? (bx >> 2) : -1, 16}; pg8::EpiBf16<0> E{(bf16*)(ws + WS_U), UP};
          const unsigned nd = (S.cs >= 0 && S.cs < 64) ? (unsigned)((64 - S.cs + S.Gs - 1) / S.Gs) : 0u;
          if (nd) pg8::gemm_phase<pg8::EpiBf16<0>, pg8::SampleTilesOrder, false, true>((PG8_LAS unsigned char*)lds, g, S, E);
          flag_signal((unsigned*)(ws + WS_BAR) + 4224 + 64 * l, nd); }
        phase_scan(p, l, sm);
        xcd_barrier(xbar);
        phase_post(p, l, sm);
        xcd_barrier(xbar);
        { unsigned char* ws = WSB; const float* modl = (const float*)(ws + WS_MOD) + (size_t)l * 136 * 6144;
          pg8::Gemm g{(const bf16*)(ws + WS_H), (const bf16*)(ws + WS_WTOUT) + (size_t)l * DM * DM, MP, DM, DM, DM}; pg8::StaticOrder S; S.init(MP, DM, 1, (int)gridDim.x, (int)blockIdx.x);
          if (l == 0) { pg8::EpiRes<true> E{INP(0), (bf16*)(ws + WS_X16), modl + 2048}; pg8::gemm_phase<pg8::EpiRes<true>, pg8::StaticOrder, true, true>((PG8_LAS unsigned char*)lds, g, S, E); }
          else { pg8::EpiRes<false> E{nullptr, (bf16*)(ws + WS_X16), modl + 2048}; pg8::gemm_phase<pg8::EpiRes<false>, pg8::StaticOrder, true, true>((PG8_LAS unsigned char*)lds, g, S, E); }
          pg8::Gemm g2{(const bf16*)(ws + WS_H), (const bf16*)(ws + WS_WTOUT) + (size_t)l * DM * DM, MROWS, DM, DM / 4, DM}; pg8::SampleSplitOrder S2{(int)gridDim.x, (int)blockIdx.x};
          pg8::EpiPart E2{(float*)(ws + WS_PART)}; pg8::gemm_phase<pg8::EpiPart, pg8::SampleSplitOrder, false, true>((PG8_LAS unsigned char*)lds, g2, S2, E2); }
        xcd_barrier(xbar);
        { const float* modl = (const float*)(WSB + WS_MOD) + (size_t)l * 136 * 6144;
          phase_norm(p, nullptr, l == 0 ? INP(1) : nullptr, INP(14) + l * DM, modl, 3072, 4096, 2048); }
        xcd_barrier(xbar);
        { unsigned char* ws = WSB; pg8::Gemm g{(const bf16*)(ws + WS_H), (const bf16*)(ws + WS_WTUP) + (size_t)l * DFF * DM, MP, DFF, DM, DM}; pg8::StaticOrder S; S.init(MP, DFF, 1, (int)gridDim.x, (int)blockIdx.x);
          pg8::EpiBf16<2> E{(bf16*)(ws + WS_U), DFF}; pg8::gemm_phase<pg8::EpiBf16<2>, pg8::StaticOrder, true, true>((PG8_LAS unsigned char*)lds, g, S, E); }
        xcd_barrier(xbar);
        { unsigned char* ws = WSB; const int G = (int)gridDim.x, bx = (int)blockIdx.x;
          pg8::Gemm g{(const bf16*)(ws + WS_H), (const bf16*)(ws + WS_WTUP) + (size_t)l * DFF * DM, MROWS, DFF, DM, DM};
          const int Gs = G < 64 ? G : 64; pg8::SampleTilesOrder S{Gs, bx >= G - Gs ? bx - (G - Gs) : -1, 16}; pg8::EpiBf16<2> E{(bf16*)(ws + WS_U), DFF};
          const unsigned nd = (S.cs >= 0 && S.cs < 64) ? (unsigned)((64 - S.cs + S.Gs - 1) / S.Gs) : 0u;
          if (nd) pg8::gemm_phase<pg8::EpiBf16<2>, pg8::SampleTilesOrder, false, true>((PG8_LAS unsigned char*)lds, g, S, E);
          flag_signal((unsigned*)(ws + WS_BAR) + 4352 + 64 * l, nd); }
        { unsigned char* ws = WSB; const float* modl = (const float*)(ws + WS_MOD) + (size_t)l * 136 * 6144;
          pg8::Gemm g{(const bf16*)(ws + WS_U), (const bf16*)(ws + WS_WTDN) + (size_t)l * DM * DFF, MP, DM, DFF, DFF}; pg8::StaticOrder S; S.init(MP, DM, 1, (int)gridDim.x, (int)blockIdx.x);
          pg8::EpiRes<false> E{nullptr, (bf16*)(ws + WS_X16), modl + 5120}; pg8::gemm_phase<pg8::EpiRes<false>, pg8::StaticOrder, true, true>((PG8_LAS unsigned char*)lds, g, S, E);
          if ((int)blockIdx.x < 64) flag_wait((unsigned*)(ws + WS_BAR) + 4352 + 64 * l, 64u);
          pg8::Gemm g2{(const bf16*)(ws + WS_U), (const bf16*)(ws + WS_WTDN) + (size_t)l * DM * DFF, MROWS, DM, DFF / 4, DFF}; pg8::SampleSplitOrder S2{(int)gridDim.x, (int)blockIdx.x};
          pg8::EpiPart E2{(float*)(ws + WS_PART)}; pg8::gemm_phase<pg8::EpiPart, pg8::SampleSplitOrder, false, true>((PG8_LAS unsigned char*)lds, g2, S2, E2); }
        xcd_barrier(xbar);
    }
    phase_final(p);
}

extern "C" void kernel_launch(void* const* d_in, const int* in_sizes, int n_in, void* d_out, int out_size, void* d_ws, size_t ws_size, hipStream_t stream) {
    static int grid = 0;
    if (grid == 0) {
        if (n_in != 44 || (size_t)out_size != O_TOTAL || ws_size < WS_END) { fprintf(stderr, "kernel_launch: unexpected shapes: n_in %d out %d ws %zu\n", n_in, out_size, ws_size); grid = -1; return; }
        int dev = 0, cus = 0, per_cu = 0;
        hipGetDevice(&dev); hipDeviceGetAttribute(&cus, hipDeviceAttributeMultiprocessorCount, dev);
        if (hipFuncSetAttribute((const void*)hybrid_fwd, hipFuncAttributeMaxDynamicSharedMemorySize, LDS_BYTES) != hipSuccess) { fprintf(stderr, "kernel_launch: hipFuncSetAttribute failed\n"); grid = -1; return; }
        if (hipOccupancyMaxActiveBlocksPerMultiprocessor(&per_cu, (const void*)hybrid_fwd, NTHR, LDS_BYTES) != hipSuccess || per_cu < 1) { fprintf(stderr, "kernel_launch: occupancy query failed (%d)\n", per_cu); grid = -1; return; }
        grid = cus * per_cu;
    }
    if (grid < 0) return;
    KP p{};
    for (int i = 0; i < 44; ++i) p.in.v[i] = (const float*)d_in[i];
    p.out.v = (float*)d_out; p.ws.v = (unsigned char*)d_ws;
    void* args[] = {&p};
    hipError_t e = hipLaunchCooperativeKernel((const void*)hybrid_fwd, dim3(grid), dim3(NTHR), args, LDS_BYTES, stream);
    if (e != hipSuccess) fprintf(stderr, "kernel_launch: cooperative launch failed: %s (grid %d)\n", hipGetErrorString(e), grid);
}
```

Before: 2.243 ms.

## Pack two decode batch elements into each sample scan work item

Sample-path scan items now cover two adjacent decode sequences (16 contiguous rows) instead of one. The preprocessing and load stage runs once over both sequences, with boundary fixups so that token-shift and conv history for the second sequence come from its own input state. The scanner resets its state between the two 8-token halves and writes per-sequence states. This halves the number of sample items and amortizes per-item setup, barriers and atomic dispatch, at the cost of more complex boundary logic and fewer items to balance across blocks.

```diff
diff --git a/kernel.hip b/kernel.hip
--- a/kernel.hip
+++ b/kernel.hip
@@ -444,8 +444,8 @@
     bf16* Y = (bf16*)(p.ws + WS_H) + (size_t)it.row0 * DM + 0 * 256 + it.h * 64;
     float* sbase_o = p.out + (it.tr ? O_SWKV : O_PWKV) + (((size_t)l * it.NB + it.b) * 4 + it.h) * 4096 + sub * 4;
     const float* sbase_i = p.in[3] + (((size_t)l * BS + it.b) * 4 + it.h) * 4096 + sub * 4;
-    f32x4 S0 = {0.f, 0.f, 0.f, 0.f}, S1 = S0, Q0 = S0, Q1 = S0;
-    if (it.tr) { const float* q = sbase_i + ((wv >> 2) * 32 + rp) * 64; Q0 = *(const f32x4*)q; Q1 = *(const f32x4*)(q + 16 * 64); }
+    f32x4 S0 = {0.f, 0.f, 0.f, 0.f}, S1 = S0, Q0 = S0, Q1 = S0, R0 = S0, R1 = S0;
+    if (it.tr) { const float* q = sbase_i + ((wv >> 2) * 32 + rp) * 64; Q0 = *(const f32x4*)q; Q1 = *(const f32x4*)(q + 16 * 64); R0 = *(const f32x4*)(q + 4 * 4096); R1 = *(const f32x4*)(q + 4 * 4096 + 16 * 64); }
     float yk0 = 0.f, yk1 = 0.f;
     const int pj = wv & 3, n = lane & 15, fq = lane >> 4, c = pj * 16 + n, hc = it.h * 64 + c;
     const float* mu = p.in[19] + l * 896;
@@ -458,11 +458,13 @@
     struct RwRaw { uint4 wc, wp, ac, ap; float rr[5], rk[5], rv[5]; } cur;
 #define RW_LOAD(R, bb) do { const int ta = 16 * (bb) + n;              \
         { const int tc_ = ta < T ? ta : T - 1; const bf16* q = U + (size_t)tc_ * UP + 768 + fq * 8; R.wc = *(const uint4*)q; R.ac = *(const uint4*)(q + 32); \
-          if (tc_ > 0) { R.wp = *(const uint4*)(q - UP); R.ap = *(const uint4*)(q + 32 - UP); } \
-          else if (sh0) { R.wp = pack8f(sh0 + 768 + fq * 8); R.ap = pack8f(sh0 + 800 + fq * 8); } else { R.wp = (uint4){0u, 0u, 0u, 0u}; R.ap = R.wp; } } \
+          const bool sb_ = it.tr && tc_ == 8; const float* shx_ = sb_ ? sh0 + 896 : sh0;     \
+          if (tc_ > 0 && !sb_) { R.wp = *(const uint4*)(q - UP); R.ap = *(const uint4*)(q + 32 - UP); } \
+          else if (sh0) { R.wp = pack8f(shx_ + 768 + fq * 8); R.ap = pack8f(shx_ + 800 + fq * 8); } else { R.wp = (uint4){0u, 0u, 0u, 0u}; R.ap = R.wp; } } \
         _Pragma("unroll") for (int i = 0; i < 5; ++i) { const int g = 16 * (bb) + fq * 4 - 1 + i; \
-            if (g >= 0) { R.rr[i] = ldu(U, g, hc, T); R.rk[i] = ldu(U, g, 256 + hc, T); R.rv[i] = ldu(U, g, 512 + hc, T); } \
-            else if (sh0) { R.rr[i] = sh0[hc]; R.rk[i] = sh0[256 + hc]; R.rv[i] = sh0[512 + hc]; } else { R.rr[i] = R.rk[i] = R.rv[i] = 0.f; } } } while (0)
+            const bool sb_ = it.tr && fq == 2 && i == 0; const float* shx_ = sb_ ? sh0 + 896 : sh0;     \
+            if (g >= 0 && !sb_) { R.rr[i] = ldu(U, g, hc, T); R.rk[i] = ldu(U, g, 256 + hc, T); R.rv[i] = ldu(U, g, 512 + hc, T); } \
+            else if (sh0) { R.rr[i] = shx_[hc]; R.rk[i] = shx_[256 + hc]; R.rv[i] = shx_[512 + hc]; } else { R.rr[i] = R.rk[i] = R.rv[i] = 0.f; } } } while (0)
     if (!scanner) RW_LOAD(cur, 0);
     for (int k = 0; k < NBAT + 2; ++k) {
         if (scanner || it.tr) {
@@ -470,13 +472,16 @@
             if (b >= 0 && b < NBAT) {
                 const float* SL = sm + (b & 3) * SL_SIZE; const int ns = (T - 16 * b) < 16 ? (T - 16 * b) : 16;
                 { const int hv = wv >> 2;
-                if (it.tr) { irow = hv * 32 + rp; S0 = Q0; S1 = Q1; }
+                if (it.tr) irow = hv * 32 + rp;
+                const int nsq = it.tr ? 8 : ns;
+                for (int sq = 0; sq < (it.tr ? 2 : 1); ++sq) {
+                if (it.tr) { S0 = sq ? R0 : Q0; S1 = sq ? R1 : Q1; }
 #define RW_STEP(tt, q0, q1, w, bb, kp, va, vb, sc) do { const f32x2 da = dot4x2(S0, q0, q1), db = dot4x2(S1, q0, q1); \
                     float a1, a2, b1, b2; red16x4(da.x, da.y, db.x, db.y, lp0, lp1, a1, a2, b1, b2); \
                     const float ca = sc[0] * a1, cb = sc[0] * b1;                                       \
                     const float ya = a2 - ca * sc[1] + va * sc[2], yb = b2 - cb * sc[1] + vb * sc[2]; \
                     S0 = S0 * w + (kp * va - bb * ca); S1 = S1 * w + (kp * vb - bb * cb); YKEEP2(tt, ya, yb); } while (0)
-                for (int tt = 0; tt < ns; tt += 2) {
+                for (int tt = sq * 8; tt < sq * 8 + nsq; tt += 2) {
                     const float* V0 = SL + SL_VEC + tt * VST + sub * 4; const float* V1 = V0 + VST; const float* P0 = V0 + sub * 4; const float* P1 = P0 + VST;
                     const f32x4 a0 = *(const f32x4*)P0, a1_ = *(const f32x4*)(P0 + 4), w0 = *(const f32x4*)(V0 + 128), bb0 = *(const f32x4*)(V0 + 192), kp0 = *(const f32x4*)(V0 + 256);
                     const float va0 = SL[SL_VROW + tt * 64 + irow], vb0 = SL[SL_VROW + tt * 64 + irow + 16]; const f32x4 sc0 = *(const f32x4*)(SL + SL_SCAL + tt * 8);
@@ -485,9 +490,10 @@
                     RW_STEP(tt, a0, a1_, w0, bb0, kp0, va0, vb0, sc0);
                     RW_STEP(tt + 1, e0, e1, w1, bb1, kp1, va1, vb1, sc1);
                 }
+                if (it.tr) { float* o_ = sbase_o + sq * (4 * 4096); *(f32x4*)(o_ + irow * 64) = S0; *(f32x4*)(o_ + (irow + 16) * 64) = S1; }
+                }
 #undef RW_STEP
                 YSTORE2(b);
-                if (it.tr) { *(f32x4*)(sbase_o + irow * 64) = S0; *(f32x4*)(sbase_o + (irow + 16) * 64) = S1; }
                 }
             }
         }
@@ -530,7 +536,7 @@
 #undef RW_LOAD
     if (scanner) { if (!it.tr) { *(f32x4*)(sbase_o + irow * 64) = S0; *(f32x4*)(sbase_o + (irow + 16) * 64) = S1; } }
     else if (it.h == 0 && it.half == 0) { float* so = p.out + (it.tr ? O_SSHIFT : O_PSHIFT) + ((size_t)l * it.NB + it.b) * 896;
-        for (int cc = tid - 256; cc < 896; cc += 256) so[cc] = bf2f(U[(size_t)(T - 1) * UP + cc]); }
+        for (int cc = tid - 256; cc < 896; cc += 256) { so[cc] = bf2f(U[(size_t)(it.tr ? 7 : T - 1) * UP + cc]); if (it.tr) so[896 + cc] = bf2f(U[(size_t)15 * UP + cc]); } }
 }
 
 __device__ __forceinline__ void scan_gla(const KP& p, int l, const Item& it, float* sm) {
@@ -540,10 +546,10 @@
     const int rp = (tid & 255) >> 4, sub = tid & 15, nh = it.tr ? 2 : 1; const bool lp0 = (tid & 1) != 0, lp1 = (tid & 2) != 0; int irow = it.half * 32 + rp;
     bf16* Y = (bf16*)(p.ws + WS_H) + (size_t)it.row0 * DM + 1 * 256 + it.h * 64;
     const size_t sbase = (((size_t)l * it.NB + it.b) * 4 + it.h) * 4096;
-    f32x4 S0 = {0.f, 0.f, 0.f, 0.f}, S1 = S0, Q0 = S0, Q1 = S0; float* so = p.out + (it.tr ? O_SGLA : O_PGLA) + sbase + (size_t)sub * 4 * 64; const float* si = p.in[4] + sbase + (size_t)sub * 4 * 64;
+    f32x4 S0 = {0.f, 0.f, 0.f, 0.f}, S1 = S0, Q0 = S0, Q1 = S0, R0 = S0, R1 = S0; float* so = p.out + (it.tr ? O_SGLA : O_PGLA) + sbase + (size_t)sub * 4 * 64; const float* si = p.in[4] + sbase + (size_t)sub * 4 * 64;
     if (it.tr) { const int r0 = (wv >> 2) * 32 + rp;
 #pragma unroll
-        for (int e = 0; e < 4; ++e) { Q0[e] = si[e * 64 + r0]; Q1[e] = si[e * 64 + r0 + 16]; } }
+        for (int e = 0; e < 4; ++e) { Q0[e] = si[e * 64 + r0]; Q1[e] = si[e * 64 + r0 + 16]; R0[e] = si[4 * 4096 + e * 64 + r0]; R1[e] = si[4 * 4096 + e * 64 + r0 + 16]; } }
     float yk0 = 0.f, yk1 = 0.f;
     const int pj = wv & 3, n = lane & 15, fq = lane >> 4, c = pj * 16 + n, hc = it.h * 64 + c;
     float gkw[16];
@@ -560,21 +566,25 @@
             if (b >= 0 && b < NBAT) {
                 const float* SL = sm + (b & 3) * SL_SIZE; const int ns = (T - 16 * b) < 16 ? (T - 16 * b) : 16;
                 { const int hv = wv >> 2;
-                if (it.tr) { irow = hv * 32 + rp; S0 = Q0; S1 = Q1; }
+                if (it.tr) irow = hv * 32 + rp;
+                const int nsq = it.tr ? 8 : ns;
+                for (int sq = 0; sq < (it.tr ? 2 : 1); ++sq) {
+                if (it.tr) { S0 = sq ? R0 : Q0; S1 = sq ? R1 : Q1; }
 #define GL_STEP(tt, dec, kv, qd, va, vb, qk) do { float da, db; red16x2(dot4(S0, qd), dot4(S1, qd), lp0, da, db); const float ya = da + va * qk, yb = db + vb * qk; \
                     S0 = S0 * dec + kv * va; S1 = S1 * dec + kv * vb; YKEEP2(tt, ya, yb); } while (0)
-                for (int tt = 0; tt < ns; tt += 2) {
+                for (int tt = sq * 8; tt < sq * 8 + nsq; tt += 2) {
                     const float* V0 = SL + SL_VEC + tt * VST + sub * 4; const float* V1 = V0 + VST;
                     const f32x4 qd0 = *(const f32x4*)(V0 + 128), dec0 = *(const f32x4*)V0, kv0 = *(const f32x4*)(V0 + 64); const float va0 = SL[SL_VROW + tt * 64 + irow], vb0 = SL[SL_VROW + tt * 64 + irow + 16], qk0 = SL[SL_SCAL + tt * 8];
                     const f32x4 qd1 = *(const f32x4*)(V1 + 128), dec1 = *(const f32x4*)V1, kv1 = *(const f32x4*)(V1 + 64); const float va1 = SL[SL_VROW + (tt + 1) * 64 + irow], vb1 = SL[SL_VROW + (tt + 1) * 64 + irow + 16], qk1 = SL[SL_SCAL + (tt + 1) * 8];
                     GL_STEP(tt, dec0, kv0, qd0, va0, vb0, qk0);
                     GL_STEP(tt + 1, dec1, kv1, qd1, va1, vb1, qk1);
                 }
+                if (it.tr) { float* o_ = so + sq * (4 * 4096);
+#pragma unroll
+                    for (int e = 0; e < 4; ++e) { o_[e * 64 + irow] = S0[e]; o_[e * 64 + irow + 16] = S1[e]; } }
+                }
 #undef GL_STEP
                 YSTORE2(b);
-                if (it.tr) {
-#pragma unroll
-                    for (int e = 0; e < 4; ++e) { so[e * 64 + irow] = S0[e]; so[e * 64 + irow + 16] = S1[e]; } }
                 }
             }
         }
@@ -617,10 +627,10 @@
     const int rp = (tid & 255) >> 4, sub = tid & 15, nh = it.tr ? 2 : 1; const bool lp0 = (tid & 1) != 0, lp1 = (tid & 2) != 0; int irow = it.half * 32 + rp;
     bf16* Y = (bf16*)(p.ws + WS_H) + (size_t)it.row0 * DM + 2 * 256 + it.h * 64;
     const size_t sbase = (((size_t)l * it.NB + it.b) * 4 + it.h) * 4096;
-    f32x4 S0 = {0.f, 0.f, 0.f, 0.f}, S1 = S0, Q0 = S0, Q1 = S0; float* so = p.out + (it.tr ? O_SDN : O_PDN) + sbase + (size_t)sub * 4 * 64; const float* si = p.in[6] + sbase + (size_t)sub * 4 * 64;
+    f32x4 S0 = {0.f, 0.f, 0.f, 0.f}, S1 = S0, Q0 = S0, Q1 = S0, R0 = S0, R1 = S0; float* so = p.out + (it.tr ? O_SDN : O_PDN) + sbase + (size_t)sub * 4 * 64; const float* si = p.in[6] + sbase + (size_t)sub * 4 * 64;
     if (it.tr) { const int r0 = (wv >> 2) * 32 + rp;
 #pragma unroll
-        for (int e = 0; e < 4; ++e) { Q0[e] = si[e * 64 + r0]; Q1[e] = si[e * 64 + r0 + 16]; } }
+        for (int e = 0; e < 4; ++e) { Q0[e] = si[e * 64 + r0]; Q1[e] = si[e * 64 + r0 + 16]; R0[e] = si[4 * 4096 + e * 64 + r0]; R1[e] = si[4 * 4096 + e * 64 + r0 + 16]; } }
     float yk0 = 0.f, yk1 = 0.f;
     const int pj = wv & 3, n = lane & 15, fq = lane >> 4, c = pj * 16 + n, hc = it.h * 64 + c;
     float cw[3][4];
@@ -631,7 +641,7 @@
     const float nA = -__expf(p.in[34][l * 4 + it.h]), dtb = p.in[35][l * 4 + it.h];
     struct DnRaw { float xin[3][7]; } cur;
 #define DN_LOAD(R, bb) do { _Pragma("unroll") for (int pt = 0; pt < 3; ++pt) _Pragma("unroll") for (int i = 0; i < 7; ++i) { const int g = 16 * (bb) + fq * 4 - 3 + i; \
-        R.xin[pt][i] = g >= 0 ? ldu(U, g, pt * 256 + hc, T) : (cv0 ? cv0[(3 + g) * 768 + pt * 256 + hc] : 0.f); } } while (0)
+        R.xin[pt][i] = (it.tr && fq == 2 && i < 3) ? cv0[(3 + i) * 768 + pt * 256 + hc] : g >= 0 ? ldu(U, g, pt * 256 + hc, T) : (cv0 ? cv0[(3 + g) * 768 + pt * 256 + hc] : 0.f); } } while (0)
     if (!scanner) DN_LOAD(cur, 0);
     for (int k = 0; k < NBAT + 2; ++k) {
         if (scanner || it.tr) {
@@ -639,13 +649,16 @@
             if (b >= 0 && b < NBAT) {
                 const float* SL = sm + (b & 3) * SL_SIZE; const int ns = (T - 16 * b) < 16 ? (T - 16 * b) : 16;
                 { const int hv = wv >> 2;
-                if (it.tr) { irow = hv * 32 + rp; S0 = Q0; S1 = Q1; }
+                if (it.tr) irow = hv * 32 + rp;
+                const int nsq = it.tr ? 8 : ns;
+                for (int sq = 0; sq < (it.tr ? 2 : 1); ++sq) {
+                if (it.tr) { S0 = sq ? R0 : Q0; S1 = sq ? R1 : Q1; }
 #define DN_STEP(tt, q0, q1, kv, va, vb, sc, sq) do { const f32x2 da = dot4x2(S0, q0, q1), db = dot4x2(S1, q0, q1);        \
                     float a1, a2, b1, b2; red16x4(da.x, da.y, db.x, db.y, lp0, lp1, a1, a2, b1, b2); \
                     const float na = sc[1] * (va - sc[0] * sc[2] * a1), nb = sc[1] * (vb - sc[0] * sc[2] * b1); \
                     const float ya = sc[0] * sc[3] * a2 + na * sq, yb = sc[0] * sc[3] * b2 + nb * sq; \
                     S0 = S0 * sc[0] + kv * (na * sc[2]); S1 = S1 * sc[0] + kv * (nb * sc[2]); YKEEP2(tt, ya, yb); } while (0)
-                for (int tt = 0; tt < ns; tt += 2) {
+                for (int tt = sq * 8; tt < sq * 8 + nsq; tt += 2) {
                     const float* V0 = SL + SL_VEC + tt * VST + sub * 4; const float* V1 = V0 + VST; const float* P0 = V0 + sub * 4; const float* P1 = P0 + VST;
                     const f32x4 a0 = *(const f32x4*)P0, a1_ = *(const f32x4*)(P0 + 4), kv0 = *(const f32x4*)(V0 + 128);
                     const float va0 = SL[SL_VROW + tt * 64 + irow], vb0 = SL[SL_VROW + tt * 64 + irow + 16]; const f32x4 sc0 = *(const f32x4*)(SL + SL_SCAL + tt * 8); const float sq0 = SL[SL_SCAL + tt * 8 + 4];
@@ -654,11 +667,12 @@
                     DN_STEP(tt, a0, a1_, kv0, va0, vb0, sc0, sq0);
                     DN_STEP(tt + 1, e0, e1, kv1, va1, vb1, sc1, sq1);
                 }
+                if (it.tr) { float* o_ = so + sq * (4 * 4096);
+#pragma unroll
+                    for (int e = 0; e < 4; ++e) { o_[e * 64 + irow] = S0[e]; o_[e * 64 + irow + 16] = S1[e]; } }
+                }
 #undef DN_STEP
                 YSTORE2(b);
-                if (it.tr) {
-#pragma unroll
-                    for (int e = 0; e < 4; ++e) { so[e * 64 + irow] = S0[e]; so[e * 64 + irow + 16] = S1[e]; } }
                 }
             }
         }
@@ -691,7 +705,7 @@
 #pragma unroll
         for (int e = 0; e < 4; ++e) { so[e * 64 + irow] = S0[e]; so[e * 64 + irow + 16] = S1[e]; } } }
     else if (it.h == 0 && it.half == 0) { float* so = p.out + (it.tr ? O_SDNC : O_PDNC) + ((size_t)l * it.NB + it.b) * 3 * 768;
-        for (int i = tid - 256; i < 3 * 768; i += 256) { const int rr = i / 768, cc = i % 768; so[i] = bf2f(U[(size_t)(T - 3 + rr) * UP + cc]); } }
+        for (int i = tid - 256; i < 3 * 768; i += 256) { const int rr = i / 768, cc = i % 768; so[i] = bf2f(U[(size_t)((it.tr ? 5 : T - 3) + rr) * UP + cc]); if (it.tr) so[3 * 768 + i] = bf2f(U[(size_t)(13 + rr) * UP + cc]); } }
 }
 
 __device__ __forceinline__ void scan_ssd(const KP& p, int l, const Item& it, float* sm) {
@@ -704,8 +718,8 @@
     bf16* Y = (bf16*)(p.ws + WS_H) + (size_t)it.row0 * DM + 3 * 256 + it.h * 64;
     const size_t sbase = (((size_t)l * it.NB + it.b) * 4 + it.h) * 64 * 128 + sub * 8; float* so = p.out + (it.tr ? O_SSSM : O_PSSM) + sbase; const float* si = p.in[8] + sbase;
     V8 S0, S1; S0.a = (f32x4){0.f, 0.f, 0.f, 0.f}; S0.b = S0.a; S1 = S0;
-    V8 Q0 = S0, Q1 = S0;
-    if (it.tr) { const int r0 = (wv >> 2) * 32 + rp; Q0 = ld8(si + r0 * 128); Q1 = ld8(si + (r0 + 16) * 128); }
+    V8 Q0 = S0, Q1 = S0, R0 = S0, R1 = S0;
+    if (it.tr) { const int r0 = (wv >> 2) * 32 + rp; Q0 = ld8(si + r0 * 128); Q1 = ld8(si + (r0 + 16) * 128); R0 = ld8(si + 4 * 8192 + r0 * 128); R1 = ld8(si + 4 * 8192 + (r0 + 16) * 128); }
     float yk0 = 0.f, yk1 = 0.f;
     const int pj = wv & 3, n = lane & 15, fq = lane >> 4, c = pj * 16 + n;
     int ch[5]; ch[0] = it.h * 64 + c; ch[1] = 256 + grp * 128 + pj * 32 + n; ch[2] = ch[1] + 16; ch[3] = ch[1] + 256; ch[4] = ch[3] + 16;
@@ -717,7 +731,7 @@
     const float nA = -__expf(p.in[40][l * 4 + it.h]), dtb = p.in[39][l * 4 + it.h], Dh = p.in[41][l * 4 + it.h];
     struct SsRaw { float xin[5][7]; } cur;
 #define SS_LOAD(R, bb) do { _Pragma("unroll") for (int q = 0; q < 5; ++q) _Pragma("unroll") for (int i = 0; i < 7; ++i) { const int g = 16 * (bb) + fq * 4 - 3 + i; \
-        R.xin[q][i] = g >= 0 ? ldu(UX, g, ch[q], T) : (cv0 ? cv0[(3 + g) * 768 + ch[q]] : 0.f); } } while (0)
+        R.xin[q][i] = (it.tr && fq == 2 && i < 3) ? cv0[(3 + i) * 768 + ch[q]] : g >= 0 ? ldu(UX, g, ch[q], T) : (cv0 ? cv0[(3 + g) * 768 + ch[q]] : 0.f); } } while (0)
     if (!scanner) SS_LOAD(cur, 0);
     for (int k = 0; k < NBAT + 2; ++k) {
         if (scanner || it.tr) {
@@ -725,20 +739,24 @@
             if (b >= 0 && b < NBAT) {
                 const float* SL = sm + (b & 3) * SL_SIZE; const int ns = (T - 16 * b) < 16 ? (T - 16 * b) : 16;
                 { const int hv = wv >> 2;
-                if (it.tr) { irow = hv * 32 + rp; S0 = Q0; S1 = Q1; }
+                if (it.tr) irow = hv * 32 + rp;
+                const int nsq = it.tr ? 8 : ns;
+                for (int sq = 0; sq < (it.tr ? 2 : 1); ++sq) {
+                if (it.tr) { S0 = sq ? R0 : Q0; S1 = sq ? R1 : Q1; }
 #define SS_STEP(tt, Bv, Cv, xa, xb, sc) do { float da, db; red16x2(dot8(S0, Cv), dot8(S1, Cv), lp0, da, db); const float ta = xa * sc[1], tb = xb * sc[1];        \
                     const float ya = sc[0] * da + ta * sc[2] + Dh * xa, yb = sc[0] * db + tb * sc[2] + Dh * xb; \
                     S0.a = S0.a * sc[0] + Bv.a * ta; S0.b = S0.b * sc[0] + Bv.b * ta; S1.a = S1.a * sc[0] + Bv.a * tb; S1.b = S1.b * sc[0] + Bv.b * tb; YKEEP2(tt, ya, yb); } while (0)
-                for (int tt = 0; tt < ns; tt += 2) {
+                for (int tt = sq * 8; tt < sq * 8 + nsq; tt += 2) {
                     const float* V0 = SL + SL_VEC + tt * VST + sub * 8; const float* V1 = V0 + VST;
                     const V8 C0 = ld8(V0 + 128), B0 = ld8(V0); const float xa0 = SL[SL_VROW + tt * 64 + irow], xb0 = SL[SL_VROW + tt * 64 + irow + 16]; const f32x4 sc0 = *(const f32x4*)(SL + SL_SCAL + tt * 8);
                     const V8 C1 = ld8(V1 + 128), B1 = ld8(V1); const float xa1 = SL[SL_VROW + (tt + 1) * 64 + irow], xb1 = SL[SL_VROW + (tt + 1) * 64 + irow + 16]; const f32x4 sc1 = *(const f32x4*)(SL + SL_SCAL + (tt + 1) * 8);
                     SS_STEP(tt, B0, C0, xa0, xb0, sc0);
                     SS_STEP(tt + 1, B1, C1, xa1, xb1, sc1);
                 }
+                if (it.tr) { float* o0 = so + sq * (4 * 8192) + irow * 128; float* o1 = o0 + 16 * 128; *(f32x4*)o0 = S0.a; *(f32x4*)(o0 + 4) = S0.b; *(f32x4*)o1 = S1.a; *(f32x4*)(o1 + 4) = S1.b; }
+                }
 #undef SS_STEP
                 YSTORE2(b);
-                if (it.tr) { float* o0 = so + irow * 128; float* o1 = so + (irow + 16) * 128; *(f32x4*)o0 = S0.a; *(f32x4*)(o0 + 4) = S0.b; *(f32x4*)o1 = S1.a; *(f32x4*)(o1 + 4) = S1.b; }
                 }
             }
         }
@@ -768,12 +786,12 @@
 #undef SS_LOAD
     if (scanner) { if (!it.tr) { float* o0 = so + irow * 128; float* o1 = so + (irow + 16) * 128; *(f32x4*)o0 = S0.a; *(f32x4*)(o0 + 4) = S0.b; *(f32x4*)o1 = S1.a; *(f32x4*)(o1 + 4) = S1.b; } }
     else if (it.h == 0 && it.half == 0) { float* so = p.out + (it.tr ? O_SSSC : O_PSSC) + ((size_t)l * it.NB + it.b) * 3 * 768;
-        for (int i = tid - 256; i < 3 * 768; i += 256) { const int rr = i / 768, cc = i % 768; so[i] = bf2f(UX[(size_t)(T - 3 + rr) * UP + cc]); } }
+        for (int i = tid - 256; i < 3 * 768; i += 256) { const int rr = i / 768, cc = i % 768; so[i] = bf2f(UX[(size_t)((it.tr ? 5 : T - 3) + rr) * UP + cc]); if (it.tr) so[3 * 768 + i] = bf2f(UX[(size_t)(13 + rr) * UP + cc]); } }
 }
 
 __device__ __forceinline__ void run_item(const KP& p, int l, int tr, int idx, float* sm) {
-    Item it; it.tr = tr; const int mixer = idx & 3; int r = idx >> 2; if (tr) it.half = 0; else { it.half = r & 1; r >>= 1; } it.h = r & 3; it.b = r >> 2;
-    it.T = tr ? TS : TP; it.NB = tr ? BS : BP; it.row0 = tr ? MP + it.b * TS : it.b * TP;
+    Item it; it.tr = tr; const int mixer = idx & 3; int r = idx >> 2; if (tr) it.half = 0; else { it.half = r & 1; r >>= 1; } it.h = r & 3; it.b = tr ? 2 * (r >> 2) : (r >> 2);
+    it.T = tr ? 2 * TS : TP; it.NB = tr ? BS : BP; it.row0 = tr ? MP + it.b * TS : it.b * TP;
     if (mixer == 0) scan_rwkv(p, l, it, sm); else if (mixer == 1) scan_gla(p, l, it, sm); else if (mixer == 2) scan_dn(p, l, it, sm); else scan_ssd(p, l, it, sm);
     __syncthreads();
 }
@@ -788,7 +806,7 @@
 }
 __device__ __forceinline__ void phase_scan(const KP& p, int l, float* sm) {
     const int G = gridDim.x;
-    constexpr int NPI = 4 * BP * 4 * 2, NSI = 4 * BS * 4;
+    constexpr int NPI = 4 * BP * 4 * 2, NSI = 4 * (BS / 2) * 4;
     for (int i = blockIdx.x; i < NPI; i += G) run_item(p, l, 0, i, sm);
     unsigned* q = (unsigned*)(p.ws + WS_BAR) + 4096 + 64 * l;
     flag_wait((unsigned*)(p.ws + WS_BAR) + 4224 + 64 * l, 64u);
```

Result: no change. 2.240 ms (-0.1%).
